# Kernel optimization log

Measured on AMD Instinct MI355X. Metric: run time of the kernel, lower is better.

The kernel has to match this reference:

```python
"""One layer of a bidirectional hybrid encoder trunk (Hymba-style parallel head groups).

Layer (pre-RMSNorm everywhere, shared residual stream):
  x = x + 1/2 * SwiGLU_1(RMSNorm(x))                      # macaron first half-step FFN
  h = RMSNorm(x); P = h @ W_in                            # ONE combined projection
  P -> [A: q,k,v for 8 dilated-attention heads | B: q,k,v for 8 differential heads]
  A: QK-norm + partial rotary, LongNet mixture of dilated sliding windows
     (128,1),(512,4),(2048,16), centred, keys gathered by stride,
     per-pattern outputs combined by their softmax denominators
  B: QK-norm + partial rotary, differential attention softmax(Q1K1) - lam*softmax(Q2K2)
  per-head output RMS norms, concat over head groups, ONE output projection W_out
  x = x + mix
  x = x + 1/2 * SwiGLU_2(RMSNorm(x))                      # macaron second half-step FFN

Input x: (BATCH, SEQ, D_MODEL) float32. Output: (BATCH, SEQ, D_MODEL).
"""
import jax, jax.numpy as jnp
from jax import lax
import numpy as np

D_MODEL = 2048
BATCH = 2
SEQ = 4096
DEPTH = 1

HEAD_DIM = 128
MIX_WIDTH = D_MODEL
A_WIDTH = MIX_WIDTH // 2
B_WIDTH = MIX_WIDTH - A_WIDTH
A_HEADS = A_WIDTH // HEAD_DIM
B_SUB_DIM = HEAD_DIM // 2
B_HEADS = B_WIDTH // (2 * B_SUB_DIM)
B_VDIM = 2 * B_SUB_DIM
IN_WIDTH = 3 * A_WIDTH + 3 * B_WIDTH
D_FF = 5632
ROPE_THETA = 500000.0
ROPE_FRACTION = 4
DILATED_PATTERNS = ((128, 1), (512, 4), (2048, 16))
Q_BLOCK = 128
EPS = 1e-6


def rms_norm(x, g):
    x32 = x.astype(jnp.float32)
    y = x32 * lax.rsqrt(jnp.mean(x32 * x32, axis=-1, keepdims=True) + EPS)
    return (y * g.astype(jnp.float32)).astype(x.dtype)


def swiglu_ffn(x, g, w_in, w_out):
    h = rms_norm(x, g)
    gate, up = jnp.split(h @ w_in, 2, axis=-1)
    return (jax.nn.silu(gate) * up) @ w_out


def partial_rope(x):
    S, hd = x.shape[1], x.shape[-1]
    rd = hd // ROPE_FRACTION
    half = rd // 2
    inv = ROPE_THETA ** (-jnp.arange(0, rd, 2, dtype=jnp.float32) / rd)
    ang = jnp.arange(S, dtype=jnp.float32)[:, None] * inv[None, :]
    bshape = (S,) + (1,) * (x.ndim - 3) + (half,)
    cos = jnp.cos(ang).reshape(bshape).astype(x.dtype)
    sin = jnp.sin(ang).reshape(bshape).astype(x.dtype)
    x1, x2, xp = x[..., :half], x[..., half:rd], x[..., rd:]
    return jnp.concatenate([x1 * cos - x2 * sin, x2 * cos + x1 * sin, xp], axis=-1)


def dilated_offsets():
    offs = []
    for window, dil in DILATED_PATTERNS:
        half = window // (2 * dil)
        offs.append(dil * jnp.arange(-half, half + 1, dtype=jnp.int32))
    return offs


def dilated_mixture_attention(q, k, v):
    B, H, S, hd = q.shape
    scale = hd ** -0.5
    offsets = dilated_offsets()

    def block(i):
        start = i * Q_BLOCK
        qb = lax.dynamic_slice_in_dim(q, start, Q_BLOCK, axis=2)
        pos = start + jnp.arange(Q_BLOCK, dtype=jnp.int32)
        outs, lses = [], []
        for offs in offsets:
            kpos = pos[:, None] + offs[None, :]
            valid = (kpos >= 0) & (kpos < S)
            idx = jnp.clip(kpos, 0, S - 1)
            kg = k[:, :, idx]
            vg = v[:, :, idx]
            s = jnp.einsum('bhqd,bhqkd->bhqk', qb, kg).astype(jnp.float32) * scale
            s = jnp.where(valid[None, None], s, -jnp.inf)
            lse = jax.nn.logsumexp(s, axis=-1)
            p = jnp.exp(s - lse[..., None])
            outs.append(jnp.einsum('bhqk,bhqkd->bhqd', p.astype(v.dtype), vg))
            lses.append(lse)
        o = jnp.stack(outs, axis=3)
        w = jax.nn.softmax(jnp.stack(lses, axis=-1), axis=-1)
        return jnp.einsum('bhqg,bhqgd->bhqd', w.astype(v.dtype), o)

    out = lax.map(block, jnp.arange(S // Q_BLOCK))
    return out.transpose(1, 2, 0, 3, 4).reshape(B, H, S, hd)


def differential_attention(q, k, v, lam):
    B, H, S = q.shape[:3]
    scale = q.shape[-1] ** -0.5

    def block(i):
        qb = lax.dynamic_slice_in_dim(q, i * Q_BLOCK, Q_BLOCK, axis=2)
        s = jnp.einsum('bhqcd,bhkcd->bhcqk', qb, k).astype(jnp.float32) * scale
        p = jax.nn.softmax(s, axis=-1)
        a = p[:, :, 0] - lam * p[:, :, 1]
        return jnp.einsum('bhqk,bhkd->bhqd', a.astype(v.dtype), v)

    out = lax.map(block, jnp.arange(S // Q_BLOCK))
    return out.transpose(1, 2, 0, 3, 4).reshape(B, H, S, v.shape[-1])


def hybrid_layer(x, layer_idx, ffn1_norm, ffn1_w_in, ffn1_w_out, mix_norm, w_in,
                 a_q_norm, a_k_norm, b_q_norm, b_k_norm,
                 lambda_q1, lambda_k1, lambda_q2, lambda_k2,
                 a_out_norm, b_out_norm, w_out, ffn2_norm, ffn2_w_in, ffn2_w_out):
    B, S, _ = x.shape
    x = x + 0.5 * swiglu_ffn(x, ffn1_norm, ffn1_w_in, ffn1_w_out)

    h = rms_norm(x, mix_norm)
    proj = h @ w_in
    a_q, a_k, a_v, b_q, b_k, b_v = jnp.split(
        proj, np.cumsum([A_WIDTH] * 3 + [B_WIDTH] * 2).tolist(), axis=-1)

    a_q = partial_rope(rms_norm(a_q.reshape(B, S, A_HEADS, HEAD_DIM), a_q_norm))
    a_k = partial_rope(rms_norm(a_k.reshape(B, S, A_HEADS, HEAD_DIM), a_k_norm))
    a_v = a_v.reshape(B, S, A_HEADS, HEAD_DIM)
    a_o = dilated_mixture_attention(a_q.transpose(0, 2, 1, 3), a_k.transpose(0, 2, 1, 3),
                                    a_v.transpose(0, 2, 1, 3))
    a_o = rms_norm(a_o, a_out_norm)

    b_q = partial_rope(rms_norm(b_q.reshape(B, S, B_HEADS, 2, B_SUB_DIM), b_q_norm))
    b_k = partial_rope(rms_norm(b_k.reshape(B, S, B_HEADS, 2, B_SUB_DIM), b_k_norm))
    b_v = b_v.reshape(B, S, B_HEADS, B_VDIM)
    lambda_init = 0.8 - 0.6 * float(np.exp(-0.3 * layer_idx))
    lam = (jnp.exp(jnp.sum(lambda_q1.astype(jnp.float32) * lambda_k1.astype(jnp.float32)))
           - jnp.exp(jnp.sum(lambda_q2.astype(jnp.float32) * lambda_k2.astype(jnp.float32)))
           + lambda_init)
    b_o = differential_attention(b_q.transpose(0, 2, 1, 3, 4), b_k.transpose(0, 2, 1, 3, 4),
                                 b_v.transpose(0, 2, 1, 3), lam)
    b_o = rms_norm(b_o, b_out_norm) * (1.0 - lambda_init)

    mixed = jnp.concatenate([a_o.transpose(0, 2, 1, 3).reshape(B, S, A_WIDTH),
                             b_o.transpose(0, 2, 1, 3).reshape(B, S, B_WIDTH)], axis=-1)
    x = x + mixed @ w_out

    x = x + 0.5 * swiglu_ffn(x, ffn2_norm, ffn2_w_in, ffn2_w_out)
    return x


def setup_inputs(seed: int = 0) -> dict:
    key = jax.random.key(seed)
    ks = jax.random.split(key, 20)
    f32 = jnp.float32

    def nrm(k, shape, scale):
        return jax.random.normal(k, shape, f32) * scale

    def gain(k, shape):
        return 1.0 + 0.02 * jax.random.normal(k, shape, f32)

    return {
        "x": jax.random.normal(ks[0], (BATCH, SEQ, D_MODEL), f32),
        "ffn1_norm": gain(ks[1], (DEPTH, D_MODEL)),
        "ffn1_w_in": nrm(ks[2], (DEPTH, D_MODEL, 2 * D_FF), D_MODEL ** -0.5),
        "ffn1_w_out": nrm(ks[3], (DEPTH, D_FF, D_MODEL), D_FF ** -0.5),
        "mix_norm": gain(ks[4], (DEPTH, D_MODEL)),
        "w_in": nrm(ks[5], (DEPTH, D_MODEL, IN_WIDTH), D_MODEL ** -0.5),
        "a_q_norm": gain(ks[6], (DEPTH, HEAD_DIM)),
        "a_k_norm": gain(ks[7], (DEPTH, HEAD_DIM)),
        "b_q_norm": gain(ks[8], (DEPTH, B_SUB_DIM)),
        "b_k_norm": gain(ks[9], (DEPTH, B_SUB_DIM)),
        "lambda_q1": nrm(ks[10], (DEPTH, B_SUB_DIM), 0.1),
        "lambda_k1": nrm(ks[11], (DEPTH, B_SUB_DIM), 0.1),
        "lambda_q2": nrm(ks[12], (DEPTH, B_SUB_DIM), 0.1),
        "lambda_k2": nrm(ks[13], (DEPTH, B_SUB_DIM), 0.1),
        "a_out_norm": gain(ks[14], (DEPTH, HEAD_DIM)),
        "b_out_norm": gain(ks[15], (DEPTH, B_VDIM)),
        "w_out": nrm(ks[16], (DEPTH, MIX_WIDTH, D_MODEL), MIX_WIDTH ** -0.5),
        "ffn2_norm": gain(ks[17], (DEPTH, D_MODEL)),
        "ffn2_w_in": nrm(ks[18], (DEPTH, D_MODEL, 2 * D_FF), D_MODEL ** -0.5),
        "ffn2_w_out": nrm(ks[19], (DEPTH, D_FF, D_MODEL), D_FF ** -0.5),
    }


def reference(x, ffn1_norm, ffn1_w_in, ffn1_w_out, mix_norm, w_in,
              a_q_norm, a_k_norm, b_q_norm, b_k_norm,
              lambda_q1, lambda_k1, lambda_q2, lambda_k2,
              a_out_norm, b_out_norm, w_out, ffn2_norm, ffn2_w_in, ffn2_w_out):
    for l in range(DEPTH):
        x = hybrid_layer(x, l, ffn1_norm[l], ffn1_w_in[l], ffn1_w_out[l], mix_norm[l], w_in[l],
                         a_q_norm[l], a_k_norm[l], b_q_norm[l], b_k_norm[l],
                         lambda_q1[l], lambda_k1[l], lambda_q2[l], lambda_k2[l],
                         a_out_norm[l], b_out_norm[l], w_out[l],
                         ffn2_norm[l], ffn2_w_in[l], ffn2_w_out[l])
    return x
```

## Files before the change

### kernel.hip

```cpp
#include <hip/hip_runtime.h>
#include <hip/hip_cooperative_groups.h>
#include <cstdio>
#include <cstdint>
#include <cmath>
namespace cg = cooperative_groups;
namespace pg8 {
#define PG8_LAS __attribute__((address_space(3)))
typedef unsigned short bf16_t;
typedef short bf16x8 __attribute__((ext_vector_type(8)));
typedef float f32x4 __attribute__((ext_vector_type(4)));
typedef unsigned u32x4 __attribute__((ext_vector_type(4)));
constexpr int BM = 256, BK = 64, HALF = 128, HTB = HALF * BK * 2  , STAGE_BYTES = 8 * HTB, NXCD = 8, WGM = 8;

__host__ __device__ __forceinline__ int lds_byte(int r, int c) { const int st = (r >> 4) * 2 + (c >> 5), rr = r & 15, cc = c & 31, ob = rr * 64 + cc * 2; return st * 1024 + (ob ^ (((ob >> 9) & 1) << 5)); }
__host__ __device__ __forceinline__ void stage_rc(int b, int& R, int& C) { const int st = b / 1024, sb = b % 1024, swz = sb ^ (((sb >> 9) & 1) << 5); R = (st >> 1) * 16 + swz / 64; C = (st & 1) * 32 + (swz % 64) / 2; }
__host__ __device__ __forceinline__ int perm32(int rho) { const int n = rho >> 4, i = rho & 15; return 8 * (i >> 2) + 4 * n + (i & 3); }

struct Unit { int pm, pn; };
struct Gemm { const bf16_t* A; const bf16_t* Bt; int M, N, K, ld; };

struct StaticOrder {
    int nM, nN, nwg, G, c;
    __host__ __device__ void init(int M, int N, int G_, int c_) { nM = M / BM; nN = N / BM; nwg = nM * nN; G = G_; c = c_; }
    __host__ __device__ bool next(int i, Unit& u) const {
        const long L = (long)i * G + c; if (L >= nwg) return false;
        int wgid = (int)L; { const int q = nwg / NXCD, r = nwg % NXCD, xcd = wgid % NXCD, off = wgid / NXCD; wgid = (xcd < r ? xcd * (q + 1) : r * (q + 1) + (xcd - r) * q) + off; }
        const int nig = WGM * nN, gid = wgid / nig, fm = gid * WGM, gsz = (nM - fm) < WGM ? (nM - fm) : WGM;
        u.pm = fm + ((wgid % nig) % gsz); u.pn = (wgid % nig) / gsz; return true;
    }
    __device__ __forceinline__ void a_ready(const Unit&) const {}
    __device__ __forceinline__ void done(const Unit&) const {}
};

__device__ __forceinline__ unsigned cvt_pk_bf16(float lo, float hi) { unsigned r; asm volatile("v_cvt_pk_bf16_f32 %0, %1, %2" : "=v"(r) : "v"(lo), "v"(hi)); return r; }
typedef float f32x2 __attribute__((ext_vector_type(2)));

typedef unsigned u32x2 __attribute__((ext_vector_type(2)));
constexpr int LDK = 2176, LDQ = 6272;
__device__ __forceinline__ float fast_silu(float g) { return g * __builtin_amdgcn_rcpf(1.0f + __expf(-g)); }

struct EpiSwiGLU {
    static constexpr bool PERM = true, AFTER_DRAIN = false;
    bf16_t* O; int ldc; const float* rowss;
    __device__ __forceinline__ void operator()(f32x4 (&acc)[2][2][4][2], const Unit& u, int wr, int wc, int fr, int fq) const {
        const int row0 = u.pm * BM + wr * 64 + fr; const int col0 = u.pn * HALF + wc * 32 + 8 * fq;
#pragma unroll
        for (int ai = 0; ai < 2; ++ai)
#pragma unroll
            for (int m = 0; m < 4; ++m) {
                const int row = row0 + ai * HALF + m * 16;
                float rs = 1.0f; if (rowss) rs = __builtin_amdgcn_rsqf(rowss[row] * (1.0f / 2048.0f) + 1e-6f);
                f32x4 g0 = acc[ai][0][m][0] * rs, g1 = acc[ai][0][m][1] * rs, u0 = acc[ai][1][m][0] * rs, u1 = acc[ai][1][m][1] * rs;
                u32x4 w;
                w.x = cvt_pk_bf16(fast_silu(g0[0]) * u0[0], fast_silu(g0[1]) * u0[1]); w.y = cvt_pk_bf16(fast_silu(g0[2]) * u0[2], fast_silu(g0[3]) * u0[3]);
                w.z = cvt_pk_bf16(fast_silu(g1[0]) * u1[0], fast_silu(g1[1]) * u1[1]); w.w = cvt_pk_bf16(fast_silu(g1[2]) * u1[2], fast_silu(g1[3]) * u1[3]);
                *(u32x4*)(O + (size_t)row * ldc + col0) = w;
            }
    }
};

template <bool NORMOUT> struct EpiResid {
    static constexpr bool PERM = false, AFTER_DRAIN = false;
    const float* base; float* out; float alpha; bf16_t* xn; const float* gain; float* rowss;
    __device__ __forceinline__ void operator()(f32x4 (&acc)[2][2][4][2], const Unit& u, int wr, int wc, int fr, int fq) const {
        const int row0 = u.pm * BM + wr * 64 + fr; const int col0 = u.pn * BM + wc * 32 + 4 * fq;
        f32x4 gv[2][2];
        if (NORMOUT) {
#pragma unroll
            for (int bj = 0; bj < 2; ++bj)
#pragma unroll
                for (int n = 0; n < 2; ++n) gv[bj][n] = *(const f32x4*)(gain + col0 + bj * HALF + n * 16);
        }
#pragma unroll
        for (int ai = 0; ai < 2; ++ai)
#pragma unroll
            for (int m = 0; m < 4; ++m) {
                const int row = row0 + ai * HALF + m * 16; const size_t off = (size_t)row * 2048 + col0; float ss = 0.f;
#pragma unroll
                for (int bj = 0; bj < 2; ++bj)
#pragma unroll
                    for (int n = 0; n < 2; ++n) {
                        const f32x4 b = *(const f32x4*)(base + off + bj * HALF + n * 16);
                        const f32x4 o = b + acc[ai][bj][m][n] * alpha;
                        *(f32x4*)(out + off + bj * HALF + n * 16) = o;
                        if (NORMOUT) {
                            ss += (o[0] * o[0] + o[1] * o[1]) + (o[2] * o[2] + o[3] * o[3]);
                            const f32x4 t = o * gv[bj][n]; u32x2 w; w.x = cvt_pk_bf16(t[0], t[1]); w.y = cvt_pk_bf16(t[2], t[3]);
                            *(u32x2*)(xn + (size_t)row * LDK + col0 + bj * HALF + n * 16) = w;
                        }
                    }
                if (NORMOUT) { ss += __shfl_xor(ss, 16); ss += __shfl_xor(ss, 32); if (fq == 0) atomicAdd(rowss + row, ss); }
                asm volatile("" ::: "memory");
            }
    }
};

struct EpiQKV {
    static constexpr bool PERM = false, AFTER_DRAIN = false;
    bf16_t* O; const float* rowss; const float* gtab;
    const float* ropeA; const float* ropeB;
    PG8_LAS float* xch;
    __device__ __forceinline__ void operator()(f32x4 (&acc)[2][2][4][2], const Unit& u, int wr, int wc, int fr, int fq) const {
        asm volatile("" : "+v"(fr), "+v"(fq));
        const int region = u.pn >> 2;
        const int row0 = u.pm * BM + wr * 64 + fr;
#pragma unroll
        for (int ai = 0; ai < 2; ++ai)
#pragma unroll
            for (int m = 0; m < 4; ++m) {
                const float rs = __builtin_amdgcn_rsqf(rowss[row0 + ai * HALF + m * 16] * (1.0f / 2048.0f) + 1e-6f);
#pragma unroll
                for (int bj = 0; bj < 2; ++bj)
#pragma unroll
                    for (int n = 0; n < 2; ++n) acc[ai][bj][m][n] = acc[ai][bj][m][n] * rs;
            }
        const bool isv = (region == 2) || (region == 5);
        if (!isv) {
            const bool isA = region < 2;
#pragma unroll
            for (int ai = 0; ai < 2; ++ai)
#pragma unroll
                for (int m = 0; m < 4; ++m)
#pragma unroll
                    for (int bj = 0; bj < 2; ++bj) {
                        const f32x4 a = acc[ai][bj][m][0], b = acc[ai][bj][m][1];
                        float s = ((a[0] * a[0] + a[1] * a[1]) + (a[2] * a[2] + a[3] * a[3])) + ((b[0] * b[0] + b[1] * b[1]) + (b[2] * b[2] + b[3] * b[3]));
                        s += __shfl_xor(s, 16); s += __shfl_xor(s, 32);
                        if (fq == 0) xch[((ai * HALF + wr * 64 + m * 16 + fr) * 2 + bj) * 4 + wc] = s;
                    }
            asm volatile("s_waitcnt lgkmcnt(0)" ::: "memory"); __builtin_amdgcn_s_barrier(); asm volatile("" ::: "memory");
            const float* gptr = gtab + (region < 2 ? region : region - 1) * 128;
            const int dbase = isA ? wc * 32 : (wc & 1) * 32;
            f32x4 gv[2]; gv[0] = *(const f32x4*)(gptr + dbase + 4 * fq); gv[1] = *(const f32x4*)(gptr + dbase + 16 + 4 * fq);
            const float qs = region == 0 ? (0.08838834764831845f * 1.4426950408889634f) : (region == 3 ? (0.125f * 1.4426950408889634f) : 1.0f);
#pragma unroll
            for (int ai = 0; ai < 2; ++ai)
#pragma unroll
                for (int m = 0; m < 4; ++m) {
                    const int rl = ai * HALF + wr * 64 + m * 16 + fr; const int spos = (u.pm * BM + rl) & 4095;
#pragma unroll
                    for (int bj = 0; bj < 2; ++bj) {
                        const f32x4 p = *(const PG8_LAS f32x4*)(xch + (rl * 2 + bj) * 4);
                        float rn;
                        if (isA) rn = __builtin_amdgcn_rsqf(((p[0] + p[1]) + (p[2] + p[3])) * (1.0f / 128.0f) + 1e-6f);
                        else rn = __builtin_amdgcn_rsqf(((wc < 2) ? (p[0] + p[1]) : (p[2] + p[3])) * (1.0f / 64.0f) + 1e-6f);
                        f32x4 v0 = acc[ai][bj][m][0] * rn * gv[0], v1 = acc[ai][bj][m][1] * rn * gv[1];
                        if (isA) {
                            if (wc == 0) {
                                const f32x4 cs = *(const f32x4*)(ropeA + spos * 16 + 4 * fq), sn = *(const f32x4*)(ropeA + 4096 * 16 + spos * 16 + 4 * fq);
                                const f32x4 x1 = v0, x2 = v1; v0 = x1 * cs - x2 * sn; v1 = x2 * cs + x1 * sn;
                            }
                        } else {
                            if ((wc & 1) == 0) {
                                const f32x4 cs = *(const f32x4*)(ropeB + spos * 8 + 4 * (fq & 1)), sn = *(const f32x4*)(ropeB + 4096 * 8 + spos * 8 + 4 * (fq & 1));
                                f32x4 pt; pt[0] = __shfl_xor(v0[0], 32); pt[1] = __shfl_xor(v0[1], 32); pt[2] = __shfl_xor(v0[2], 32); pt[3] = __shfl_xor(v0[3], 32);
                                v0 = (fq < 2) ? (v0 * cs - pt * sn) : (v0 * cs + pt * sn);
                            }
                        }
                        acc[ai][bj][m][0] = v0 * qs; acc[ai][bj][m][1] = v1 * qs;
                    }
                }
        }
        const int col0 = u.pn * BM + wc * 32 + 4 * fq;
#pragma unroll
        for (int ai = 0; ai < 2; ++ai)
#pragma unroll
            for (int m = 0; m < 4; ++m) { bf16_t* rowp = O + (size_t)(row0 + ai * HALF + m * 16) * LDQ + col0;
#pragma unroll
                for (int bj = 0; bj < 2; ++bj)
#pragma unroll
                    for (int n = 0; n < 2; ++n) { const f32x4 v = acc[ai][bj][m][n]; u32x2 w; w.x = cvt_pk_bf16(v[0], v[1]); w.y = cvt_pk_bf16(v[2], v[3]); *(u32x2*)(rowp + bj * HALF + n * 16) = w; } }
    }
};
template <class Epi, class Sched, bool ALIGN_EPI = false, bool SP2 = false>
__device__ __forceinline__ void gemm_phase(PG8_LAS unsigned char* lds, const Gemm g, const Sched& S, const Epi& E) {
    int tid_ = threadIdx.x; asm volatile("" : "+v"(tid_));
    const int tid = tid_, wid = __builtin_amdgcn_readfirstlane(tid >> 6), lane = tid & 63, wr = wid >> 2, wc = wid & 3, fr = lane & 15, fq = lane >> 4;
    const int K = g.ld, nt = g.K / BK;
    unsigned voffA[2], voffB[2];
#pragma unroll
    for (int i = 0; i < 2; ++i) { int R, C; stage_rc(tid * 16 + i * 8192, R, C); const int Rb = Epi::PERM ? ((R & ~31) + perm32(R & 31)) : R;
        voffA[i] = (unsigned)(R * K + C) * 2u; voffB[i] = (unsigned)(Rb * K + C) * 2u; }
    const size_t kstep = (size_t)(BK * 2);
    const size_t hstep = (size_t)HALF * K * 2;
    const size_t tstep = 2 * hstep;
    const unsigned ldsw = (unsigned)wid * 1024u;
    const int aoff = lds_byte(wr * 64 + fr, fq * 8), boff = lds_byte(wc * 32 + fr, fq * 8);
#define PG8_SA(b, h) (((b) * 2 + (h)) * HTB)
#define PG8_SB(b, h) ((4 + (b) * 2 + (h)) * HTB)
#define PG8_STAGE(bufoff, gbase, voff) do { _Pragma("unroll") for (int _i = 0; _i < 2; ++_i) \
        __builtin_amdgcn_global_load_lds((const unsigned*)((const char*)(gbase) + (voff)[_i]), (PG8_LAS unsigned*)(lds + (bufoff) + ldsw + _i * 8192), 16, 0, 0); } while (0)
#define PG8_LDA(dst, b, h) do { _Pragma("unroll") for (int m = 0; m < 4; ++m) _Pragma("unroll") for (int k = 0; k < 2; ++k) dst[m][k] = *(const PG8_LAS bf16x8*)(lds + PG8_SA(b, h) + aoff + m * 2048 + k * 1024); } while (0)
#define PG8_LDB(dst, b, h) do { _Pragma("unroll") for (int n = 0; n < 2; ++n) _Pragma("unroll") for (int k = 0; k < 2; ++k) dst[n][k] = *(const PG8_LAS bf16x8*)(lds + PG8_SB(b, h) + boff + n * 2048 + k * 1024); } while (0)
#define PG8_MMA(ai, bj, At, Bt) do { __builtin_amdgcn_s_setprio(1); _Pragma("unroll") for (int m = 0; m < 4; ++m) _Pragma("unroll") for (int n = 0; n < 2; ++n) _Pragma("unroll") for (int k = 0; k < 2; ++k) \
        acc[ai][bj][m][n] = __builtin_amdgcn_mfma_f32_16x16x32_bf16(Bt[n][k], At[m][k], acc[ai][bj][m][n], 0, 0, 0); __builtin_amdgcn_s_setprio(0); } while (0)
#define PG8_WAIT_V(n) asm volatile("s_waitcnt vmcnt(" #n ")" ::: "memory")
#define PG8_WAIT_L(n) asm volatile("s_waitcnt lgkmcnt(" #n ")" ::: "memory")
#define PG8_BAR __builtin_amdgcn_s_barrier()
#define PG8_SCHED __builtin_amdgcn_sched_barrier(0)
    Unit cur, nxt; int ui = 0;
    if (!S.next(0, cur)) return;
    f32x4 acc[2][2][4][2];
#pragma unroll
    for (int a = 0; a < 2; ++a)
#pragma unroll
        for (int b = 0; b < 2; ++b)
#pragma unroll
            for (int m = 0; m < 4; ++m)
#pragma unroll
                for (int n = 0; n < 2; ++n) acc[a][b][m][n] = (f32x4){0.f, 0.f, 0.f, 0.f};
    bf16x8 At[4][2], B0[2][2], B1[2][2];
    const char* cA = (const char*)g.A + (size_t)cur.pm * tstep; const char* cB = (const char*)g.Bt + (size_t)cur.pn * tstep;
    S.a_ready(cur);
    if constexpr (SP2) {
        PG8_STAGE(PG8_SB(0, 0), cB, voffB); PG8_STAGE(PG8_SB(0, 1), cB + hstep, voffB); PG8_STAGE(PG8_SA(0, 0), cA, voffA); PG8_STAGE(PG8_SA(0, 1), cA + hstep, voffA);
        if (wr == 1) PG8_BAR;
        PG8_WAIT_V(2); PG8_BAR;
        PG8_STAGE(PG8_SB(1, 0), cB + kstep, voffB); PG8_STAGE(PG8_SA(1, 0), cA + kstep, voffA); PG8_STAGE(PG8_SB(1, 1), cB + hstep + kstep, voffB);
        PG8_WAIT_V(6); PG8_BAR;
    } else {
        PG8_STAGE(PG8_SB(0, 0), cB, voffB); PG8_STAGE(PG8_SA(0, 0), cA, voffA); PG8_STAGE(PG8_SB(0, 1), cB + hstep, voffB); PG8_STAGE(PG8_SA(0, 1), cA + hstep, voffA);
        if (wr == 1) PG8_BAR;
        PG8_WAIT_V(4); PG8_BAR;
        PG8_STAGE(PG8_SB(1, 0), cB + kstep, voffB); PG8_STAGE(PG8_SA(1, 0), cA + kstep, voffA); PG8_STAGE(PG8_SB(1, 1), cB + hstep + kstep, voffB);
        PG8_WAIT_V(6); PG8_BAR;
    }
    for (;;) {
        const bool has_next = S.next(ui + 1, nxt);
        const char* nA = has_next ? (const char*)g.A + (size_t)nxt.pm * tstep : cA; const char* nB = has_next ? (const char*)g.Bt + (size_t)nxt.pn * tstep : cB;
        for (int t = 0; t < nt; t += 2) {
            const bool last = (t == nt - 2);
            const char* a1 = cA + (size_t)(t + 1) * kstep;
            const char* a2 = last ? nA : cA + (size_t)(t + 2) * kstep; const char* b2 = last ? nB : cB + (size_t)(t + 2) * kstep;
            const char* a3 = a2 + kstep; const char* b3 = b2 + kstep;
            if (last && has_next) S.a_ready(nxt);
            if constexpr (SP2) {
            PG8_LDB(B0, 0, 0); PG8_LDB(B1, 0, 1); PG8_SCHED; PG8_LDA(At, 0, 0); PG8_STAGE(PG8_SA(1, 1), a1 + hstep, voffA);
            PG8_WAIT_V(8); PG8_WAIT_L(0); PG8_BAR; PG8_MMA(0, 0, At, B0); PG8_MMA(0, 1, At, B1); PG8_BAR; PG8_SCHED;
            PG8_LDA(At, 0, 1); PG8_STAGE(PG8_SB(0, 0), b2, voffB); PG8_STAGE(PG8_SB(0, 1), b2 + hstep, voffB); PG8_STAGE(PG8_SA(0, 0), a2, voffA);
            PG8_WAIT_V(8); PG8_WAIT_L(0); PG8_BAR; PG8_MMA(1, 0, At, B0); PG8_MMA(1, 1, At, B1); PG8_BAR; PG8_SCHED;
            PG8_LDB(B0, 1, 0); PG8_LDB(B1, 1, 1); PG8_SCHED; PG8_LDA(At, 1, 0); PG8_STAGE(PG8_SA(0, 1), a2 + hstep, voffA);
            PG8_WAIT_V(8); PG8_WAIT_L(0); PG8_BAR; PG8_MMA(0, 0, At, B0); PG8_MMA(0, 1, At, B1); PG8_BAR; PG8_SCHED;
            PG8_LDA(At, 1, 1); PG8_STAGE(PG8_SB(1, 0), b3, voffB); PG8_STAGE(PG8_SB(1, 1), b3 + hstep, voffB); PG8_STAGE(PG8_SA(1, 0), a3, voffA);
            PG8_WAIT_V(8); PG8_WAIT_L(0); PG8_BAR; PG8_MMA(1, 0, At, B0); PG8_MMA(1, 1, At, B1); PG8_BAR; PG8_SCHED;
            } else {
            PG8_LDB(B0, 0, 0); PG8_SCHED; PG8_LDA(At, 0, 0); PG8_STAGE(PG8_SA(1, 1), a1 + hstep, voffA);
            PG8_WAIT_L(8); PG8_BAR; PG8_WAIT_L(0); PG8_MMA(0, 0, At, B0); PG8_BAR; PG8_SCHED;
            PG8_LDB(B1, 0, 1); PG8_STAGE(PG8_SB(0, 0), b2, voffB);
            PG8_BAR; PG8_WAIT_L(0); PG8_MMA(0, 1, At, B1); PG8_BAR;
            PG8_LDA(At, 0, 1); PG8_STAGE(PG8_SA(0, 0), a2, voffA);
            PG8_BAR; PG8_WAIT_L(0); PG8_MMA(1, 0, At, B0); PG8_BAR; PG8_SCHED;
            PG8_STAGE(PG8_SB(0, 1), b2 + hstep, voffB);
            PG8_WAIT_V(6); PG8_BAR; PG8_MMA(1, 1, At, B1); PG8_BAR;
            PG8_LDB(B0, 1, 0); PG8_SCHED; PG8_LDA(At, 1, 0); PG8_STAGE(PG8_SA(0, 1), a2 + hstep, voffA);
            PG8_WAIT_L(8); PG8_BAR; PG8_WAIT_L(0); PG8_MMA(0, 0, At, B0); PG8_BAR; PG8_SCHED;
            PG8_LDB(B1, 1, 1); PG8_STAGE(PG8_SB(1, 0), b3, voffB);
            PG8_BAR; PG8_WAIT_L(0); PG8_MMA(0, 1, At, B1); PG8_BAR;
            PG8_LDA(At, 1, 1); PG8_STAGE(PG8_SA(1, 0), a3, voffA);
            PG8_BAR; PG8_WAIT_L(0); PG8_MMA(1, 0, At, B0); PG8_BAR; PG8_SCHED;
            PG8_STAGE(PG8_SB(1, 1), b3 + hstep, voffB);
            PG8_WAIT_V(6); PG8_BAR; PG8_MMA(1, 1, At, B1); PG8_BAR;
            }
        }
        if constexpr (ALIGN_EPI) { if (wr == 0) PG8_BAR; }
        if constexpr (!Epi::AFTER_DRAIN) { E(acc, cur, wr, wc, fr, fq); S.done(cur); }
        if (!has_next) break;
#pragma unroll
        for (int a = 0; a < 2; ++a)
#pragma unroll
            for (int b = 0; b < 2; ++b)
#pragma unroll
                for (int m = 0; m < 4; ++m)
#pragma unroll
                    for (int n = 0; n < 2; ++n) acc[a][b][m][n] = (f32x4){0.f, 0.f, 0.f, 0.f};
        cur = nxt; cA = nA; cB = nB; ++ui;
        if constexpr (ALIGN_EPI) { if (wr == 1) PG8_BAR; }
    }
    PG8_WAIT_V(0);
    if constexpr (!ALIGN_EPI) { if (wr == 0) PG8_BAR; }
    PG8_BAR;
    if constexpr (Epi::AFTER_DRAIN) { E.fused(acc, cur, wr, wc, fr, fq, lds, wid, lane); S.done(cur); }
#undef PG8_SA
#undef PG8_SB
#undef PG8_STAGE
#undef PG8_LDA
#undef PG8_LDB
#undef PG8_MMA
#undef PG8_WAIT_V
#undef PG8_WAIT_L
#undef PG8_BAR
#undef PG8_SCHED
}
}

namespace att {
#define LAS __attribute__((address_space(3)))
typedef unsigned short bf16_t;
typedef short bf16x8 __attribute__((ext_vector_type(8)));
typedef short s16x4 __attribute__((ext_vector_type(4)));
typedef short v4i16_t __attribute__((ext_vector_type(4)));
typedef float f32x16 __attribute__((ext_vector_type(16)));
typedef float f32x4 __attribute__((ext_vector_type(4)));
typedef unsigned u32x4 __attribute__((ext_vector_type(4)));
typedef unsigned u32x2 __attribute__((ext_vector_type(2)));
typedef float f32x2_t __attribute__((ext_vector_type(2))); typedef __bf16 bf16x2_t __attribute__((ext_vector_type(2)));
constexpr int SEQ = 4096, INW = 6272, DMODEL = 2176;
constexpr int KP = 272, VP = 320;
constexpr int DIFF_TILE = 64 * KP + 64 * VP;
constexpr int DIL_WAVE = 32 * KP + 32 * VP;
__device__ __forceinline__ unsigned cvtpk(float lo, float hi) { f32x2_t v = {lo, hi}; bf16x2_t b = __builtin_convertvector(v, bf16x2_t); return __builtin_bit_cast(unsigned, b); }
__device__ __forceinline__ int crow(int r, int hi) { return (r & 3) + 8 * (r >> 2) + 4 * hi; }
__device__ __forceinline__ s16x4 vtr(const LAS char* p) { return __builtin_bit_cast(s16x4, __builtin_amdgcn_ds_read_tr16_b64_v4i16((LAS v4i16_t*)p)); }
__device__ __forceinline__ bf16x8 packp(const f32x16& p, int s) {
    u32x4 w; w.x = cvtpk(p[8 * s], p[8 * s + 1]); w.y = cvtpk(p[8 * s + 2], p[8 * s + 3]); w.z = cvtpk(p[8 * s + 4], p[8 * s + 5]); w.w = cvtpk(p[8 * s + 6], p[8 * s + 7]);
    return __builtin_bit_cast(bf16x8, w);
}
#define MFMA32(a, b, c) __builtin_amdgcn_mfma_f32_32x32x16_bf16((a), (b), (c), 0, 0, 0)

__device__ __forceinline__ void diff_unit(LAS char* lds, const bf16_t* QKV, bf16_t* MIX, int b, int h, int qblk, float lam, float negM, const float* g_bout, int tid, int wid, int lane) {
    const int c = wid >> 2, r32 = lane & 31, hh = lane >> 5, cb = (lane >> 4) & 1, q_ = (lane & 15) >> 2, p_ = lane & 3;
    const size_t rowbase = (size_t)b * SEQ; const int q0 = qblk * 128 + (wid & 3) * 32;
    bf16x8 qf[4];
    { const bf16_t* qp = QKV + (rowbase + q0 + r32) * INW + 3072 + h * 128 + c * 64 + 8 * hh;
#pragma unroll
      for (int ks = 0; ks < 4; ++ks) qf[ks] = *(const bf16x8*)(qp + 16 * ks); }
    const int srow = tid >> 4, sch = tid & 15;
    const bf16_t* kg = QKV + (rowbase + srow) * INW + 4096 + h * 128 + sch * 8;
    const bf16_t* vg = kg + 1024;
    LAS char* kst = lds + srow * KP + sch * 16; LAS char* vst = lds + 64 * KP + srow * VP + sch * 16;
    f32x16 o[4];
#pragma unroll
    for (int i = 0; i < 4; ++i)
#pragma unroll
        for (int r = 0; r < 16; ++r) o[i][r] = 0.f;
    float lsum = 0.f;
    f32x16 negm;
#pragma unroll
    for (int r = 0; r < 16; ++r) negm[r] = negM;
    u32x4 kr0, kr1, vr0, vr1;
    kr0 = *(const u32x4*)(kg); kr1 = *(const u32x4*)(kg + (size_t)32 * INW); vr0 = *(const u32x4*)(vg); vr1 = *(const u32x4*)(vg + (size_t)32 * INW);
    *(LAS u32x4*)(kst) = kr0; *(LAS u32x4*)(kst + 32 * KP) = kr1; *(LAS u32x4*)(vst) = vr0; *(LAS u32x4*)(vst + 32 * VP) = vr1;
    __syncthreads();
    const int NT = SEQ / 64;
    const LAS char* kread = lds + r32 * KP + (c * 64 + 8 * hh) * 2;
    const LAS char* vread = lds + 64 * KP + (4 * hh + q_) * VP + (16 * cb + 4 * p_) * 2;
    for (int t = 0; t < NT; ++t) {
        const int cur = (t & 1) * DIFF_TILE, nxt = DIFF_TILE - cur;
        if (t + 1 < NT) { const size_t go = (size_t)(t + 1) * 64 * INW;
            kr0 = *(const u32x4*)(kg + go); kr1 = *(const u32x4*)(kg + go + (size_t)32 * INW); vr0 = *(const u32x4*)(vg + go); vr1 = *(const u32x4*)(vg + go + (size_t)32 * INW); }
        f32x16 p0 = negm, p1 = negm;
#pragma unroll
        for (int ks = 0; ks < 4; ++ks) {
            const bf16x8 k0 = *(const LAS bf16x8*)(kread + cur + ks * 32), k1 = *(const LAS bf16x8*)(kread + cur + 32 * KP + ks * 32);
            p0 = MFMA32(k0, qf[ks], p0); p1 = MFMA32(k1, qf[ks], p1);
        }
        float sa = 0.f, sb = 0.f;
#pragma unroll
        for (int r = 0; r < 16; ++r) { p0[r] = __builtin_amdgcn_exp2f(p0[r]); p1[r] = __builtin_amdgcn_exp2f(p1[r]); sa += p0[r]; sb += p1[r]; }
        lsum += sa + sb;
        bf16x8 pf[4]; pf[0] = packp(p0, 0); pf[1] = packp(p0, 1); pf[2] = packp(p1, 0); pf[3] = packp(p1, 1);
#pragma unroll
        for (int kst4 = 0; kst4 < 4; ++kst4)
#pragma unroll
            for (int db = 0; db < 4; ++db) {
                const LAS char* a = vread + cur + kst4 * 16 * VP + db * 64;
                const s16x4 lo = vtr(a), hi = vtr(a + 8 * VP);
                const bf16x8 vf = __builtin_shufflevector(lo, hi, 0, 1, 2, 3, 4, 5, 6, 7);
                o[db] = MFMA32(vf, pf[kst4], o[db]);
            }
        if (t + 1 < NT) { *(LAS u32x4*)(kst + nxt) = kr0; *(LAS u32x4*)(kst + nxt + 32 * KP) = kr1; *(LAS u32x4*)(vst + nxt) = vr0; *(LAS u32x4*)(vst + nxt + 32 * VP) = vr1; }
        __syncthreads();
    }
    lsum += __shfl_xor(lsum, 32);
    float inv = 1.0f / lsum; if (c == 1) inv *= lam;
    LAS float* X = (LAS float*)lds + (wid & 3) * 4096;
    if (c == 1) {
#pragma unroll
        for (int db = 0; db < 4; ++db)
#pragma unroll
            for (int r = 0; r < 16; ++r) X[(db * 32 + crow(r, hh)) * 32 + r32] = o[db][r] * inv;
    }
    __syncthreads();
    if (c == 0) {
        float ss = 0.f;
#pragma unroll
        for (int db = 0; db < 4; ++db)
#pragma unroll
            for (int r = 0; r < 16; ++r) { const float v = o[db][r] * inv - X[(db * 32 + crow(r, hh)) * 32 + r32]; o[db][r] = v; ss += v * v; }
        ss += __shfl_xor(ss, 32);
        const float rn = __builtin_amdgcn_rsqf(ss * (1.0f / 128.0f) + 1e-6f) * 0.8f;
        bf16_t* op = MIX + (rowbase + q0 + r32) * DMODEL + 1024 + h * 128;
#pragma unroll
        for (int db = 0; db < 4; ++db)
#pragma unroll
            for (int g4 = 0; g4 < 4; ++g4) { const int d0 = db * 32 + 8 * g4 + 4 * hh; const f32x4 gg = *(const f32x4*)(g_bout + d0);
                u32x2 w; w.x = cvtpk(o[db][4 * g4] * rn * gg[0], o[db][4 * g4 + 1] * rn * gg[1]); w.y = cvtpk(o[db][4 * g4 + 2] * rn * gg[2], o[db][4 * g4 + 3] * rn * gg[3]);
                *(u32x2*)(op + d0) = w; }
    }
    __syncthreads();
}

__device__ __forceinline__ void dil_unit(LAS char* wl, const bf16_t* QKV, bf16_t* MIX, int b, int h, int r16, int ib, float negM, const float* g_aout, int lane) {
    const int r32 = lane & 31, hh = lane >> 5, cb = (lane >> 4) & 1, q_ = (lane & 15) >> 2, p_ = lane & 3;
    const size_t rowbase = (size_t)b * SEQ;
    const int tq = r16 + 16 * (32 * ib + r32);
    bf16x8 qf[8];
    { const bf16_t* qp = QKV + (rowbase + tq) * INW + h * 128 + 8 * hh;
#pragma unroll
      for (int ks = 0; ks < 8; ++ks) qf[ks] = *(const bf16x8*)(qp + 16 * ks); }
    f32x16 o[4];
#pragma unroll
    for (int i = 0; i < 4; ++i)
#pragma unroll
        for (int r = 0; r < 16; ++r) o[i][r] = 0.f;
    float lsum = 0.f;
    f32x16 negm;
#pragma unroll
    for (int r = 0; r < 16; ++r) negm[r] = negM;
    const int lrow = lane >> 4, lch = lane & 15;
    const bf16_t* kvg = QKV + rowbase * INW + 1024 + h * 128 + lch * 8;
    LAS char* kst = wl + lrow * KP + lch * 16; LAS char* vst = wl + 32 * KP + lrow * VP + lch * 16;
    const LAS char* kread = wl + r32 * KP + 8 * hh * 2;
    const LAS char* vread = wl + 32 * KP + (4 * hh + q_) * VP + (16 * cb + 4 * p_) * 2;
    int klo0, khi0, klo1, khi1, klo2, khi2;
    { const int bq = 32 * ib;               int lo_i = bq - 64; if (lo_i < 0) lo_i = 0; klo0 = lo_i >> 5; khi0 = (bq + 31 + 64) >> 5;      if (khi0 > 7) khi0 = 7; }
    { const int bq = (r16 >> 2) + 128 * ib; int lo_i = bq - 64; if (lo_i < 0) lo_i = 0; klo1 = lo_i >> 5; khi1 = (bq + 31 * 4 + 64) >> 5;  if (khi1 > 31) khi1 = 31; }
    { const int bq = r16 + 512 * ib;        int lo_i = bq - 64; if (lo_i < 0) lo_i = 0; klo2 = lo_i >> 5; khi2 = (bq + 31 * 16 + 64) >> 5; if (khi2 > 127) khi2 = 127; }
    int pat = 0, kb = klo0;
    u32x4 kr[8], vr[8];
#define DIL_LOAD(PAT, KB) do { const int sh_ = 4 - 2 * (PAT); const int rc_ = r16 & ((1 << sh_) - 1); \
        _Pragma("unroll") for (int i = 0; i < 8; ++i) { const int tok = rc_ + ((32 * (KB) + lrow + 4 * i) << sh_); const bf16_t* gp = kvg + (size_t)tok * INW; kr[i] = *(const u32x4*)gp; vr[i] = *(const u32x4*)(gp + 1024); } } while (0)
    DIL_LOAD(pat, kb);
    for (;;) {
#pragma unroll
        for (int i = 0; i < 8; ++i) { *(LAS u32x4*)(kst + 4 * i * KP) = kr[i]; *(LAS u32x4*)(vst + 4 * i * VP) = vr[i]; }
        __builtin_amdgcn_fence(__ATOMIC_RELEASE, "wavefront"); __builtin_amdgcn_wave_barrier(); __builtin_amdgcn_fence(__ATOMIC_ACQUIRE, "wavefront");
        const int cpat = pat, ckb = kb;
        { const int hi_c = pat == 0 ? khi0 : (pat == 1 ? khi1 : khi2);
          if (kb < hi_c) ++kb; else { ++pat; kb = pat == 1 ? klo1 : klo2; } }
        const bool more = pat < 3;
        if (more) DIL_LOAD(pat, kb);
        const int sh = 4 - 2 * cpat, sq = 16 >> sh;
        const int qi = (r16 >> sh) + sq * 32 * ib + sq * r32;
        f32x16 p = negm;
#pragma unroll
        for (int ks = 0; ks < 8; ++ks) { const bf16x8 kf = *(const LAS bf16x8*)(kread + ks * 32); p = MFMA32(kf, qf[ks], p); }
        float sa = 0.f;
#pragma unroll
        for (int r = 0; r < 16; ++r) { const int dl = 32 * ckb + crow(r, hh) - qi; const float e = __builtin_amdgcn_exp2f(p[r]); const float pv = (dl <= 64 && dl >= -64) ? e : 0.f; p[r] = pv; sa += pv; }
        lsum += sa;
        bf16x8 pf[2]; pf[0] = packp(p, 0); pf[1] = packp(p, 1);
#pragma unroll
        for (int s = 0; s < 2; ++s)
#pragma unroll
            for (int db = 0; db < 4; ++db) {
                const LAS char* a = vread + s * 16 * VP + db * 64;
                const s16x4 lo = vtr(a), hi = vtr(a + 8 * VP);
                const bf16x8 vf = __builtin_shufflevector(lo, hi, 0, 1, 2, 3, 4, 5, 6, 7);
                o[db] = MFMA32(vf, pf[s], o[db]);
            }
        __builtin_amdgcn_fence(__ATOMIC_RELEASE, "wavefront"); __builtin_amdgcn_wave_barrier(); __builtin_amdgcn_fence(__ATOMIC_ACQUIRE, "wavefront");
        if (!more) break;
    }
#undef DIL_LOAD
    lsum += __shfl_xor(lsum, 32);
    const float inv = 1.0f / lsum; float ss = 0.f;
#pragma unroll
    for (int db = 0; db < 4; ++db)
#pragma unroll
        for (int r = 0; r < 16; ++r) { const float v = o[db][r] * inv; o[db][r] = v; ss += v * v; }
    ss += __shfl_xor(ss, 32);
    const float rn = __builtin_amdgcn_rsqf(ss * (1.0f / 128.0f) + 1e-6f);
    bf16_t* op = MIX + (rowbase + tq) * DMODEL + h * 128;
#pragma unroll
    for (int db = 0; db < 4; ++db)
#pragma unroll
        for (int g4 = 0; g4 < 4; ++g4) { const int d0 = db * 32 + 8 * g4 + 4 * hh; const f32x4 gg = *(const f32x4*)(g_aout + d0);
            u32x2 w; w.x = cvtpk(o[db][4 * g4] * rn * gg[0], o[db][4 * g4 + 1] * rn * gg[1]); w.y = cvtpk(o[db][4 * g4 + 2] * rn * gg[2], o[db][4 * g4 + 3] * rn * gg[3]);
            *(u32x2*)(op + d0) = w; }
}
}

constexpr int NWAVES = 8;
constexpr int DM = 2048, NBATCH = 2, SEQ = 4096, MROWS = NBATCH * SEQ, DFF = 5632, INW = 6144;
constexpr size_t MiB = 1u << 20;
constexpr size_t WS_CTL = 0;
constexpr size_t OFF_GTAB = 1 * MiB - 4096;
constexpr size_t OFF_BAR = 983040, BAR_BYTES = 16384;
constexpr size_t OFF_RS1 = 0, OFF_RS2 = 32768, OFF_ROPEA = 65536, OFF_ROPEB = OFF_ROPEA + 2 * 4096 * 16 * 4;
constexpr int LDK = pg8::LDK, LDQ = pg8::LDQ;
constexpr size_t WS_W1A = 1 * MiB, WS_W1B = WS_W1A + 47 * MiB, WS_WIN = WS_W1B + 22 * MiB, WS_WOUT = WS_WIN + 26 * MiB, WS_W2A = WS_WOUT + 9 * MiB, WS_W2B = WS_W2A + 47 * MiB;
constexpr size_t WS_XN = WS_W2B + 22 * MiB;
constexpr size_t WS_ACT = WS_XN + 34 * MiB;
constexpr size_t WS_MIX = WS_ACT + 98 * MiB;
constexpr size_t WS_END = WS_MIX + 34 * MiB;
constexpr int LDS_BYTES = 155648;
constexpr int XCH_OFF = 131072;
static_assert((size_t)11264 * LDK * 2 <= 47 * MiB && (size_t)6144 * LDK * 2 <= 26 * MiB && (size_t)2048 * LDK * 2 <= 9 * MiB && (size_t)8192 * LDK * 2 <= 34 * MiB && (size_t)8192 * LDQ * 2 <= 98 * MiB && att::INW == LDQ && att::DMODEL == LDK, "ws map");
static_assert(att::DIL_WAVE * 8 <= LDS_BYTES - 64 && 3456 * 4 <= BAR_BYTES && 2 * att::DIFF_TILE <= LDS_BYTES && XCH_OFF + 8192 <= LDS_BYTES, "LDS map");

#define LAS __attribute__((address_space(3)))
typedef unsigned short bf16;
typedef unsigned v4u __attribute__((ext_vector_type(4)));
typedef unsigned v2u __attribute__((ext_vector_type(2)));
typedef float f32x4 __attribute__((ext_vector_type(4)));
__device__ __forceinline__ unsigned f2bf(float f) { unsigned u = __builtin_bit_cast(unsigned, f); return (u + 0x7fffu + ((u >> 16) & 1u)) >> 16; }
__device__ __forceinline__ unsigned pk2(float lo, float hi) { return f2bf(lo) | (f2bf(hi) << 16); }
__device__ __forceinline__ float wave_sum(float v) {
#pragma unroll
    for (int o = 1; o < 64; o <<= 1) v += __shfl_xor(v, o);
    return v;
}
__device__ __forceinline__ float wave_max(float v) {
#pragma unroll
    for (int o = 1; o < 64; o <<= 1) v = fmaxf(v, __shfl_xor(v, o));
    return v;
}
template <bool GLU> __device__ __forceinline__ void p0_transpose_item(const float* W, int K, int N, bf16* WT, int ldw, LAS float* scr, int item, int lane) {
    const int nblk = N / 32, kb = item / nblk, nb = item % nblk, k0 = 64 * kb, n0 = 32 * nb;
    int r0 = n0;
    if (GLU) { const int half = N / 2; r0 = n0 < half ? (n0 >> 7) * 256 + (n0 & 127) : ((n0 - half) >> 7) * 256 + 128 + ((n0 - half) & 127); }
    const int rg = lane >> 3, c4 = lane & 7;
    f32x4 v[8];
    const float* src = W + (size_t)(k0 + rg) * N + n0 + 4 * c4;
#pragma unroll
    for (int i = 0; i < 8; ++i) v[i] = __builtin_nontemporal_load((const f32x4*)(src + (size_t)(8 * i) * N));
#pragma unroll
    for (int i = 0; i < 8; ++i) { LAS float* d = scr + (8 * i + rg) * 33 + 4 * c4; d[0] = v[i][0]; d[1] = v[i][1]; d[2] = v[i][2]; d[3] = v[i][3]; }
    asm volatile("s_waitcnt lgkmcnt(0)" ::: "memory");
    const int c = lane & 7;
#pragma unroll
    for (int j = 0; j < 4; ++j) { const int n = (lane >> 3) + 8 * j; const LAS float* s = scr + (8 * c) * 33 + n;
        v4u o; o.x = pk2(s[0 * 33], s[1 * 33]); o.y = pk2(s[2 * 33], s[3 * 33]); o.z = pk2(s[4 * 33], s[5 * 33]); o.w = pk2(s[6 * 33], s[7 * 33]);
        *(v4u*)(WT + (size_t)(r0 + n) * ldw + k0 + 8 * c) = o; }
    asm volatile("s_waitcnt lgkmcnt(0)" ::: "memory");
}

#define XB_TMO      128
#define XB_XCNT(j)  (256  + 64 * (j))
#define XB_XSUB(j)  (1280 + 64 * (j))
#define XB_XGEN(j)  (2304 + 64 * (j))
#define XB_TOP      3328
#define XB_TOPGEN   3392
#define XCD_BAR_WORDS 3456
#define XB_SPIN_CAP (1u << 18)

__device__ __forceinline__ unsigned xb_ld(unsigned* p)              { return __hip_atomic_load(p, __ATOMIC_RELAXED, __HIP_MEMORY_SCOPE_AGENT); }
__device__ __forceinline__ unsigned xb_add(unsigned* p, unsigned v) { return __hip_atomic_fetch_add(p, v, __ATOMIC_RELAXED, __HIP_MEMORY_SCOPE_AGENT); }
__device__ __forceinline__ unsigned xb_xcc_id() { return (unsigned)__builtin_amdgcn_s_getreg((3 << 11) | 20) & 0xFu; }
#define XB_SPIN(cond, bar) do { unsigned _sp = 0; while (cond) { __builtin_amdgcn_s_sleep(1); \
    if ((++_sp & 255u) == 0u) { if (xb_ld(&(bar)[XB_TMO])) break; if (_sp > XB_SPIN_CAP) { atomicAdd(&(bar)[XB_TMO], 1u); break; } } } } while (0)

struct XcdBarrier {
    unsigned* bar; unsigned x;
    volatile LAS unsigned* st;
};

__device__ __forceinline__ XcdBarrier xcd_barrier_post(unsigned* bar, volatile LAS unsigned* st) {
    XcdBarrier b; b.bar = bar; b.x = xb_xcc_id(); b.st = st;
    if (threadIdx.x == 0) (void)xb_add(&bar[XB_XCNT(b.x)], 1u);
    return b;
}
__device__ __forceinline__ void xcd_barrier_complete(unsigned* bar, unsigned x, unsigned& nloc, unsigned& nx) {
    const unsigned G = gridDim.x * gridDim.y * gridDim.z;
    unsigned sum, cnt, mine, sp = 0u;
    for (;;) {
        sum = 0u; cnt = 0u; mine = 0u;
#pragma unroll
        for (unsigned j = 0; j < 16; ++j) { const unsigned c = xb_ld(&bar[XB_XCNT(j)]); sum += c; cnt += (c > 0u) ? 1u : 0u; mine = (j == x) ? c : mine; }
        if (sum == G) break;
        __builtin_amdgcn_s_sleep(1);
        if ((++sp & 255u) == 0u) { if (xb_ld(&bar[XB_TMO])) break; if (sp > XB_SPIN_CAP) { atomicAdd(&bar[XB_TMO], 1u); break; } }
    }
    nloc = mine > 0u ? mine : 1u; nx = cnt > 0u ? cnt : 1u;
}

__device__ __forceinline__ void xcd_barrier(const XcdBarrier& b) {
    asm volatile("s_waitcnt vmcnt(0)" ::: "memory");
    __syncthreads();
    if (threadIdx.x == 0) {
        unsigned* bar = b.bar;
        __builtin_amdgcn_s_waitcnt(0);
        unsigned nloc = b.st[0], nx = b.st[1];
        if (nloc == 0u) { xcd_barrier_complete(bar, b.x, nloc, nx); b.st[0] = nloc; b.st[1] = nx; }
        const unsigned old = xb_add(&bar[XB_XSUB(b.x)], 1u);
        const unsigned gen = old / nloc;
        if (old + 1u == (gen + 1u) * nloc) {
            __builtin_amdgcn_fence(__ATOMIC_RELEASE, "agent");
            asm volatile("s_waitcnt vmcnt(0)" ::: "memory");
            const unsigned og = xb_add(&bar[XB_TOP], 1u);
            const unsigned tg = og / nx;
            if (og + 1u == (tg + 1u) * nx) xb_add(&bar[XB_TOPGEN], 1u);
            else XB_SPIN(xb_ld(&bar[XB_TOPGEN]) == tg, bar);
            __builtin_amdgcn_fence(__ATOMIC_ACQUIRE, "agent");
            xb_add(&bar[XB_XGEN(b.x)], 1u);
            asm volatile("s_waitcnt vmcnt(0)" ::: "memory");
        } else {
            XB_SPIN(xb_ld(&bar[XB_XGEN(b.x)]) == gen, bar);
            __builtin_amdgcn_fence(__ATOMIC_ACQUIRE, "agent");
            asm volatile("s_waitcnt vmcnt(0)" ::: "memory");
        }
    }
    __syncthreads();
}

struct Args {
    const float* in[20]; float* out; unsigned char* ws;
    float invA[16]; float invB[8];
};

__global__ void __launch_bounds__(NWAVES * 64) hybrid_fwd(Args args) {
    extern __shared__ __attribute__((aligned(16))) unsigned char lds_raw[];
    cg::grid_group grid = cg::this_grid();
    LAS unsigned char* lds = (LAS unsigned char*)lds_raw;
    const int tid = threadIdx.x, lane = tid & 63, wid = __builtin_amdgcn_readfirstlane(tid >> 6);
    const int G = gridDim.x, bx = blockIdx.x;
    unsigned char* ws = args.ws;
    volatile LAS unsigned* MISC = (volatile LAS unsigned*)(lds + LDS_BYTES - 64);
    if (tid < 16) MISC[tid] = 0u;
    __syncthreads();
    const XcdBarrier bar = xcd_barrier_post((unsigned*)(ws + OFF_BAR), MISC + 8);
    if (G == 0x7fffffff) grid.sync();
    const float* x = args.in[0];
    float* out = args.out;
    float* rowss1 = (float*)(ws + OFF_RS1); float* rowss2 = (float*)(ws + OFF_RS2);
    float* gtab = (float*)(ws + OFF_GTAB); float* ropeA = (float*)(ws + OFF_ROPEA); float* ropeB = (float*)(ws + OFF_ROPEB);
    bf16* W1A = (bf16*)(ws + WS_W1A); bf16* W1B = (bf16*)(ws + WS_W1B); bf16* WIN = (bf16*)(ws + WS_WIN); bf16* WOUT = (bf16*)(ws + WS_WOUT);
    bf16* W2A = (bf16*)(ws + WS_W2A); bf16* W2B = (bf16*)(ws + WS_W2B);
    bf16* XN = (bf16*)(ws + WS_XN); bf16* ACT = (bf16*)(ws + WS_ACT); bf16* QKV = (bf16*)(ws + WS_ACT); bf16* MIX = (bf16*)(ws + WS_MIX);

#ifndef REP_P0
#define REP_P0 1
#endif
#ifndef REP_DIFF
#define REP_DIFF 1
#endif
#ifndef REP_DIL
#define REP_DIL 1
#endif
#define REP_G1 1
#define REP_SHADOW 1
#define REP_G2 1
#define REP_G3 1
#define REP_G5 1
#define REP_G6 1
#define REP_G7 1
    for (int rep = 0; rep < REP_P0; ++rep) {
        LAS float* scr = (LAS float*)(lds + wid * 16384);
        const int gw = bx * NWAVES + wid, NGW = G * NWAVES;
        constexpr int I_FA = (DM / 64) * (2 * DFF / 32), I_FB = (DFF / 64) * (DM / 32), I_IN = (DM / 64) * (INW / 32), I_OUT = (DM / 64) * (DM / 32);
        for (int it = gw; it < I_FA; it += NGW) p0_transpose_item<true>(args.in[2], DM, 2 * DFF, W1A, LDK, scr, it, lane);
        const float* g1 = args.in[1];
        for (int m = gw; m < MROWS; m += NGW) {
            const f32x4* xr = (const f32x4*)(x + (size_t)m * DM) + lane; f32x4 v[8]; float s = 0.f;
#pragma unroll
            for (int j = 0; j < 8; ++j) { v[j] = xr[64 * j]; s += (v[j][0] * v[j][0] + v[j][1] * v[j][1]) + (v[j][2] * v[j][2] + v[j][3] * v[j][3]); }
            const float rstd = 1.0f / sqrtf(wave_sum(s) * (1.0f / DM) + 1e-6f);
            v2u* o8 = (v2u*)(XN + (size_t)m * LDK) + lane;
#pragma unroll
            for (int j = 0; j < 8; ++j) { const f32x4 g = *((const f32x4*)g1 + lane + 64 * j); v2u w; w.x = pk2(v[j][0] * rstd * g[0], v[j][1] * rstd * g[1]); w.y = pk2(v[j][2] * rstd * g[2], v[j][3] * rstd * g[3]); o8[64 * j] = w; }
        }
        const int gt = bx * (NWAVES * 64) + tid, NGT = G * NWAVES * 64;
        for (int i = gt; i < 2 * MROWS; i += NGT) rowss1[i] = 0.f;
        if (gt < 512) { const int t = gt >> 7, d = gt & 127; gtab[gt] = t == 0 ? args.in[6][d] : (t == 1 ? args.in[7][d] : (t == 2 ? args.in[8][d & 63] : args.in[9][d & 63])); }
        for (int i = gt; i < 4096 * 24; i += NGT) {
            const int s = i / 24, k = i % 24; const float inv = k < 16 ? args.invA[k] : args.invB[k - 16];
            const float ang = (float)s * inv; double rev = (double)ang * 0.15915494309189535; rev -= floor(rev);
            const float cs = __builtin_amdgcn_cosf((float)rev), sn = __builtin_amdgcn_sinf((float)rev);
            if (k < 16) { ropeA[s * 16 + k] = cs; ropeA[4096 * 16 + s * 16 + k] = sn; } else { ropeB[s * 8 + k - 16] = cs; ropeB[4096 * 8 + s * 8 + k - 16] = sn; }
        }
    }
    xcd_barrier(bar);

    { pg8::Gemm g{XN, W1A, MROWS, 2 * DFF, DM, LDK}; pg8::StaticOrder S; S.init(MROWS, 2 * DFF, G, bx);
      pg8::EpiSwiGLU E{ACT, DFF, nullptr};
      for (int rep = 0; rep < REP_G1; ++rep)
      pg8::gemm_phase<pg8::EpiSwiGLU, pg8::StaticOrder, true, true>(lds, g, S, E); }
    {
        constexpr int NU = (MROWS / 256) * (2 * DFF / 256);
        const int rounds = (NU + G - 1) / G; int first_idle = NU - (rounds - 1) * G, nidle = G - first_idle;
        if (nidle <= 0) { first_idle = 0; nidle = G; }
        if (bx >= first_idle) {
            LAS float* scr = (LAS float*)(lds + wid * 16384);
            const int gw = (bx - first_idle) * NWAVES + wid, NGW = nidle * NWAVES;
            constexpr int I_FA = (DM / 64) * (2 * DFF / 32), I_FB = (DFF / 64) * (DM / 32), I_IN = (DM / 64) * (INW / 32), I_OUT = (DM / 64) * (DM / 32);
            constexpr int NITEMS = I_FA + 2 * I_FB + I_IN + I_OUT;
            for (int rep = 0; rep < REP_SHADOW; ++rep)
            for (int it = gw; it < NITEMS; it += NGW) {
                int r = it;
                if (r < I_FB) { p0_transpose_item<false>(args.in[3], DFF, DM, W1B, DFF, scr, r, lane); continue; } r -= I_FB;
                if (r < I_IN) { p0_transpose_item<false>(args.in[5], DM, INW, WIN, LDK, scr, r, lane); continue; } r -= I_IN;
                if (r < I_OUT) { p0_transpose_item<false>(args.in[16], DM, DM, WOUT, LDK, scr, r, lane); continue; } r -= I_OUT;
                if (r < I_FA) { p0_transpose_item<true>(args.in[18], DM, 2 * DFF, W2A, LDK, scr, r, lane); continue; } r -= I_FA;
                p0_transpose_item<false>(args.in[19], DFF, DM, W2B, DFF, scr, r, lane);
            }
        }
    }
    xcd_barrier(bar);
    { pg8::Gemm g{ACT, W1B, MROWS, DM, DFF, DFF}; pg8::StaticOrder S; S.init(MROWS, DM, G, bx);
      if (REP_G2 > 1) { pg8::EpiResid<true> E2{x, out, 0.5f, XN, args.in[4], (float*)(ws + 900000)}; pg8::gemm_phase<pg8::EpiResid<true>, pg8::StaticOrder, true, true>(lds, g, S, E2); }
      pg8::EpiResid<true> E{x, out, 0.5f, XN, args.in[4], rowss1};
      pg8::gemm_phase<pg8::EpiResid<true>, pg8::StaticOrder, true, true>(lds, g, S, E); }
    xcd_barrier(bar);
    { pg8::Gemm g{XN, WIN, MROWS, INW, DM, LDK}; pg8::StaticOrder S; S.init(MROWS, INW, G, bx);
      pg8::EpiQKV E{QKV, rowss1, gtab, ropeA, ropeB, (LAS float*)(lds + XCH_OFF)};
      for (int rep = 0; rep < REP_G3; ++rep)
      pg8::gemm_phase<pg8::EpiQKV, pg8::StaticOrder, true, true>(lds, g, S, E); }
    xcd_barrier(bar);
    {
        const float L2E = 1.4426950408889634f;
        float gq = fmaxf(fabsf(args.in[6][lane]), fabsf(args.in[6][lane + 64])), gk = fmaxf(fabsf(args.in[7][lane]), fabsf(args.in[7][lane + 64]));
        const float negMA = -1.02f * 11.313708498984761f * wave_max(gq) * wave_max(gk) * L2E;
        const float negMB = -1.02f * 8.0f * wave_max(fabsf(args.in[8][lane])) * wave_max(fabsf(args.in[9][lane])) * L2E;
        const float lam = __expf(wave_sum(args.in[10][lane] * args.in[11][lane])) - __expf(wave_sum(args.in[12][lane] * args.in[13][lane])) + 0.2f;
        for (int rep = 0; rep < REP_DIFF; ++rep)
        for (int u = bx; u < 512; u += G) {
            const int bh = u >> 5, qblk = u & 31;
            att::diff_unit((LAS char*)lds, QKV, MIX, bh >> 3, bh & 7, qblk, lam, negMB, args.in[15], tid, wid, lane);
        }
        for (int rep = 0; rep < REP_DIL; ++rep)
        for (int wu = bx * NWAVES + wid; wu < 2048; wu += G * NWAVES) {
            const int ib = wu & 7, r16 = (wu >> 3) & 15, h = (wu >> 7) & 7, b = wu >> 10;
            att::dil_unit((LAS char*)lds + wid * att::DIL_WAVE, QKV, MIX, b, h, r16, ib, negMA, args.in[14], lane);
        }
    }
    xcd_barrier(bar);
    { pg8::Gemm g{MIX, WOUT, MROWS, DM, DM, LDK}; pg8::StaticOrder S; S.init(MROWS, DM, G, bx);
      if (REP_G5 > 1) { pg8::EpiResid<true> E2{out, (float*)(ws + WS_W1A), 1.0f, XN, args.in[17], (float*)(ws + 900000)}; pg8::gemm_phase<pg8::EpiResid<true>, pg8::StaticOrder, true, true>(lds, g, S, E2); }
      pg8::EpiResid<true> E{out, out, 1.0f, XN, args.in[17], rowss2};
      pg8::gemm_phase<pg8::EpiResid<true>, pg8::StaticOrder, true, true>(lds, g, S, E); }
    xcd_barrier(bar);
    { pg8::Gemm g{XN, W2A, MROWS, 2 * DFF, DM, LDK}; pg8::StaticOrder S; S.init(MROWS, 2 * DFF, G, bx);
      pg8::EpiSwiGLU E{ACT, DFF, rowss2};
      for (int rep = 0; rep < REP_G6; ++rep)
      pg8::gemm_phase<pg8::EpiSwiGLU, pg8::StaticOrder, true, true>(lds, g, S, E); }
    xcd_barrier(bar);
    { pg8::Gemm g{ACT, W2B, MROWS, DM, DFF, DFF}; pg8::StaticOrder S; S.init(MROWS, DM, G, bx);
      if (REP_G7 > 1) { pg8::EpiResid<false> E2{out, (float*)(ws + WS_W1A), 0.5f, nullptr, nullptr, nullptr}; pg8::gemm_phase<pg8::EpiResid<false>, pg8::StaticOrder, true, true>(lds, g, S, E2); }
      pg8::EpiResid<false> E{out, out, 0.5f, nullptr, nullptr, nullptr};
      pg8::gemm_phase<pg8::EpiResid<false>, pg8::StaticOrder, true, true>(lds, g, S, E); }
}

extern "C" void kernel_launch(void* const* d_in, const int* in_sizes, int n_in, void* d_out, int out_size, void* d_ws, size_t ws_size, hipStream_t stream) {
    static int grid = 0;
    if (grid == 0) {
        if (n_in != 20 || in_sizes[0] != MROWS * DM || out_size != MROWS * DM || ws_size < WS_END) {
            fprintf(stderr, "kernel_launch: unexpected shapes (n_in %d, in0 %d, out %d, ws %zu < %zu)\n", n_in, n_in > 0 ? in_sizes[0] : -1, out_size, ws_size, (size_t)WS_END); grid = -1; return; }
        int dev = 0, cus = 0, per_cu = 0;
        (void)hipGetDevice(&dev); (void)hipDeviceGetAttribute(&cus, hipDeviceAttributeMultiprocessorCount, dev);
        if (hipFuncSetAttribute((const void*)hybrid_fwd, hipFuncAttributeMaxDynamicSharedMemorySize, LDS_BYTES) != hipSuccess) { fprintf(stderr, "kernel_launch: hipFuncSetAttribute failed\n"); grid = -1; return; }
        if (hipOccupancyMaxActiveBlocksPerMultiprocessor(&per_cu, (const void*)hybrid_fwd, NWAVES * 64, LDS_BYTES) != hipSuccess || per_cu < 1) { fprintf(stderr, "kernel_launch: occupancy query says %d\n", per_cu); per_cu = 1; }
        (void)hipGetLastError();
        grid = cus * per_cu;
    }
    if (grid < 0) return;
    Args a{};
    for (int i = 0; i < 20; ++i) a.in[i] = (const float*)d_in[i];
    a.out = (float*)d_out; a.ws = (unsigned char*)d_ws;
    for (int i = 0; i < 16; ++i) a.invA[i] = (float)pow(500000.0, -(double)i / 16.0);
    for (int i = 0; i < 8; ++i) a.invB[i] = (float)pow(500000.0, -(double)i / 8.0);
    if (hipMemsetAsync((char*)d_ws + OFF_BAR, 0, BAR_BYTES, stream) != hipSuccess) { fprintf(stderr, "kernel_launch: memset failed\n"); return; }
    void* kargs[] = {&a};
    hipError_t e = hipLaunchCooperativeKernel((const void*)hybrid_fwd, dim3(grid), dim3(NWAVES * 64), kargs, LDS_BYTES, stream);
    if (e != hipSuccess) fprintf(stderr, "kernel_launch: cooperative launch failed: %s (grid %d)\n", hipGetErrorString(e), grid);
}
```

Before: 1.567 ms.

## Widen diff-attention key tiles, prefetch residual loads, move W2B transpose into idle slot

Differential attention now processes 128-key tiles per iteration instead of 64. The next tile's K and V global loads are interleaved with the QK and PV MFMAs so fewer loop iterations and barriers are needed, at the cost of doubled LDS per tile. The residual epilogue batch-loads base values ahead of use. Weight transposes are restructured into two-item pipelined loops, and the W2B transpose is moved to idle blocks after the second FFN-in GEMM. Lane and wave IDs are now supplied through opaque helpers and ds_bpermute shuffles to influence register and scalar allocation.

Result: no change. 1.542 ms (-1.6%).

```diff
diff --git a/kernel.hip b/kernel.hip
--- a/kernel.hip
+++ b/kernel.hip
@@ -4,6 +4,8 @@
 #include <cstdint>
 #include <cmath>
 namespace cg = cooperative_groups;
+__device__ __forceinline__ int lane_opaque() { unsigned z = 0u; asm volatile("" : "+v"(z)); return (int)__builtin_amdgcn_mbcnt_hi(~0u, __builtin_amdgcn_mbcnt_lo(~0u, z)); }
+__device__ __forceinline__ float shflx(float v, int mask, int lane) { return __builtin_bit_cast(float, __builtin_amdgcn_ds_bpermute((lane ^ mask) << 2, __builtin_bit_cast(int, v))); }
 namespace pg8 {
 #define PG8_LAS __attribute__((address_space(3)))
 typedef unsigned short bf16_t;
@@ -61,7 +63,7 @@
 
 template <bool NORMOUT> struct EpiResid {
     static constexpr bool PERM = false, AFTER_DRAIN = false;
-    const float* base; float* out; float alpha; bf16_t* xn; const float* gain; float* rowss;
+    const float* base; float* out; bf16_t* xn; const float* gain; float* rowss; float alpha;
     __device__ __forceinline__ void operator()(f32x4 (&acc)[2][2][4][2], const Unit& u, int wr, int wc, int fr, int fq) const {
         const int row0 = u.pm * BM + wr * 64 + fr; const int col0 = u.pn * BM + wc * 32 + 4 * fq;
         f32x4 gv[2][2];
@@ -72,7 +74,14 @@
                 for (int n = 0; n < 2; ++n) gv[bj][n] = *(const f32x4*)(gain + col0 + bj * HALF + n * 16);
         }
 #pragma unroll
-        for (int ai = 0; ai < 2; ++ai)
+        for (int ai = 0; ai < 2; ++ai) {
+            f32x4 bpre[4][2][2];
+#pragma unroll
+            for (int m = 0; m < 4; ++m) { const size_t off = (size_t)(row0 + ai * HALF + m * 16) * 2048 + col0;
+#pragma unroll
+                for (int bj = 0; bj < 2; ++bj)
+#pragma unroll
+                    for (int n = 0; n < 2; ++n) bpre[m][bj][n] = *(const f32x4*)(base + off + bj * HALF + n * 16); }
 #pragma unroll
             for (int m = 0; m < 4; ++m) {
                 const int row = row0 + ai * HALF + m * 16; const size_t off = (size_t)row * 2048 + col0; float ss = 0.f;
@@ -80,8 +89,7 @@
                 for (int bj = 0; bj < 2; ++bj)
 #pragma unroll
                     for (int n = 0; n < 2; ++n) {
-                        const f32x4 b = *(const f32x4*)(base + off + bj * HALF + n * 16);
-                        const f32x4 o = b + acc[ai][bj][m][n] * alpha;
+                        const f32x4 o = bpre[m][bj][n] + acc[ai][bj][m][n] * alpha;
                         *(f32x4*)(out + off + bj * HALF + n * 16) = o;
                         if (NORMOUT) {
                             ss += (o[0] * o[0] + o[1] * o[1]) + (o[2] * o[2] + o[3] * o[3]);
@@ -89,9 +97,10 @@
                             *(u32x2*)(xn + (size_t)row * LDK + col0 + bj * HALF + n * 16) = w;
                         }
                     }
-                if (NORMOUT) { ss += __shfl_xor(ss, 16); ss += __shfl_xor(ss, 32); if (fq == 0) atomicAdd(rowss + row, ss); }
-                asm volatile("" ::: "memory");
-            }
+                if (NORMOUT) { ss += shflx(ss, 16, fq * 16 + fr); ss += shflx(ss, 32, fq * 16 + fr); if (fq == 0) atomicAdd(rowss + row, ss); }
+            }
+            asm volatile("" ::: "memory");
+        }
     }
 };
 
@@ -125,7 +134,7 @@
                     for (int bj = 0; bj < 2; ++bj) {
                         const f32x4 a = acc[ai][bj][m][0], b = acc[ai][bj][m][1];
                         float s = ((a[0] * a[0] + a[1] * a[1]) + (a[2] * a[2] + a[3] * a[3])) + ((b[0] * b[0] + b[1] * b[1]) + (b[2] * b[2] + b[3] * b[3]));
-                        s += __shfl_xor(s, 16); s += __shfl_xor(s, 32);
+                        s += shflx(s, 16, fq * 16 + fr); s += shflx(s, 32, fq * 16 + fr);
                         if (fq == 0) xch[((ai * HALF + wr * 64 + m * 16 + fr) * 2 + bj) * 4 + wc] = s;
                     }
             asm volatile("s_waitcnt lgkmcnt(0)" ::: "memory"); __builtin_amdgcn_s_barrier(); asm volatile("" ::: "memory");
@@ -153,7 +162,7 @@
                         } else {
                             if ((wc & 1) == 0) {
                                 const f32x4 cs = *(const f32x4*)(ropeB + spos * 8 + 4 * (fq & 1)), sn = *(const f32x4*)(ropeB + 4096 * 8 + spos * 8 + 4 * (fq & 1));
-                                f32x4 pt; pt[0] = __shfl_xor(v0[0], 32); pt[1] = __shfl_xor(v0[1], 32); pt[2] = __shfl_xor(v0[2], 32); pt[3] = __shfl_xor(v0[3], 32);
+                                f32x4 pt; pt[0] = shflx(v0[0], 32, fq * 16 + fr); pt[1] = shflx(v0[1], 32, fq * 16 + fr); pt[2] = shflx(v0[2], 32, fq * 16 + fr); pt[3] = shflx(v0[3], 32, fq * 16 + fr);
                                 v0 = (fq < 2) ? (v0 * cs - pt * sn) : (v0 * cs + pt * sn);
                             }
                         }
@@ -173,9 +182,9 @@
     }
 };
 template <class Epi, class Sched, bool ALIGN_EPI = false, bool SP2 = false>
-__device__ __forceinline__ void gemm_phase(PG8_LAS unsigned char* lds, const Gemm g, const Sched& S, const Epi& E) {
-    int tid_ = threadIdx.x; asm volatile("" : "+v"(tid_));
-    const int tid = tid_, wid = __builtin_amdgcn_readfirstlane(tid >> 6), lane = tid & 63, wr = wid >> 2, wc = wid & 3, fr = lane & 15, fq = lane >> 4;
+__device__ __forceinline__ void gemm_phase(PG8_LAS unsigned char* lds, const Gemm g, const Sched& S, const Epi& E, const int wid_s) {
+    const int lane_ = lane_opaque();
+    const int tid = wid_s * 64 + lane_, wid = wid_s, lane = tid & 63, wr = wid >> 2, wc = wid & 3, fr = lane & 15, fq = lane >> 4;
     const int K = g.ld, nt = g.K / BK;
     unsigned voffA[2], voffB[2];
 #pragma unroll
@@ -306,7 +315,7 @@
 typedef float f32x2_t __attribute__((ext_vector_type(2))); typedef __bf16 bf16x2_t __attribute__((ext_vector_type(2)));
 constexpr int SEQ = 4096, INW = 6272, DMODEL = 2176;
 constexpr int KP = 272, VP = 320;
-constexpr int DIFF_TILE = 64 * KP + 64 * VP;
+constexpr int DIFF_TILE = 128 * KP + 128 * VP;
 constexpr int DIL_WAVE = 32 * KP + 32 * VP;
 __device__ __forceinline__ unsigned cvtpk(float lo, float hi) { f32x2_t v = {lo, hi}; bf16x2_t b = __builtin_convertvector(v, bf16x2_t); return __builtin_bit_cast(unsigned, b); }
 __device__ __forceinline__ int crow(int r, int hi) { return (r & 3) + 8 * (r >> 2) + 4 * hi; }
@@ -327,7 +336,7 @@
     const int srow = tid >> 4, sch = tid & 15;
     const bf16_t* kg = QKV + (rowbase + srow) * INW + 4096 + h * 128 + sch * 8;
     const bf16_t* vg = kg + 1024;
-    LAS char* kst = lds + srow * KP + sch * 16; LAS char* vst = lds + 64 * KP + srow * VP + sch * 16;
+    LAS char* kst = lds + srow * KP + sch * 16; LAS char* vst = lds + 128 * KP + srow * VP + sch * 16;
     f32x16 o[4];
 #pragma unroll
     for (int i = 0; i < 4; ++i)
@@ -337,28 +346,41 @@
     f32x16 negm;
 #pragma unroll
     for (int r = 0; r < 16; ++r) negm[r] = negM;
-    u32x4 kr0, kr1, vr0, vr1;
-    kr0 = *(const u32x4*)(kg); kr1 = *(const u32x4*)(kg + (size_t)32 * INW); vr0 = *(const u32x4*)(vg); vr1 = *(const u32x4*)(vg + (size_t)32 * INW);
-    *(LAS u32x4*)(kst) = kr0; *(LAS u32x4*)(kst + 32 * KP) = kr1; *(LAS u32x4*)(vst) = vr0; *(LAS u32x4*)(vst + 32 * VP) = vr1;
+    u32x4 kr[4], vr[4];
+#pragma unroll
+    for (int i = 0; i < 4; ++i) { kr[i] = *(const u32x4*)(kg + (size_t)(32 * i) * INW); vr[i] = *(const u32x4*)(vg + (size_t)(32 * i) * INW); }
+#pragma unroll
+    for (int i = 0; i < 4; ++i) { *(LAS u32x4*)(kst + 32 * i * KP) = kr[i]; *(LAS u32x4*)(vst + 32 * i * VP) = vr[i]; }
     __syncthreads();
-    const int NT = SEQ / 64;
+    const int NT = SEQ / 128;
     const LAS char* kread = lds + r32 * KP + (c * 64 + 8 * hh) * 2;
-    const LAS char* vread = lds + 64 * KP + (4 * hh + q_) * VP + (16 * cb + 4 * p_) * 2;
+    const LAS char* vread = lds + 128 * KP + (4 * hh + q_) * VP + (16 * cb + 4 * p_) * 2;
     for (int t = 0; t < NT; ++t) {
         const int cur = (t & 1) * DIFF_TILE, nxt = DIFF_TILE - cur;
-        if (t + 1 < NT) { const size_t go = (size_t)(t + 1) * 64 * INW;
-            kr0 = *(const u32x4*)(kg + go); kr1 = *(const u32x4*)(kg + go + (size_t)32 * INW); vr0 = *(const u32x4*)(vg + go); vr1 = *(const u32x4*)(vg + go + (size_t)32 * INW); }
-        f32x16 p0 = negm, p1 = negm;
+        const size_t go = (size_t)(t + 1) * 128 * INW; const bool more = t + 1 < NT;
+        if (more) {
+#pragma unroll
+            for (int i = 0; i < 4; ++i) kr[i] = *(const u32x4*)(kg + go + (size_t)(32 * i) * INW); }
+        f32x16 pA0 = negm, pA1 = negm, pB0 = negm, pB1 = negm;
 #pragma unroll
         for (int ks = 0; ks < 4; ++ks) {
             const bf16x8 k0 = *(const LAS bf16x8*)(kread + cur + ks * 32), k1 = *(const LAS bf16x8*)(kread + cur + 32 * KP + ks * 32);
-            p0 = MFMA32(k0, qf[ks], p0); p1 = MFMA32(k1, qf[ks], p1);
-        }
+            pA0 = MFMA32(k0, qf[ks], pA0); pA1 = MFMA32(k1, qf[ks], pA1);
+        }
+#pragma unroll
+        for (int ks = 0; ks < 4; ++ks) {
+            const bf16x8 k0 = *(const LAS bf16x8*)(kread + cur + 64 * KP + ks * 32), k1 = *(const LAS bf16x8*)(kread + cur + 96 * KP + ks * 32);
+            pB0 = MFMA32(k0, qf[ks], pB0); pB1 = MFMA32(k1, qf[ks], pB1);
+        }
+        if (more) {
+#pragma unroll
+            for (int i = 0; i < 4; ++i) *(LAS u32x4*)(kst + nxt + 32 * i * KP) = kr[i];
+#pragma unroll
+            for (int i = 0; i < 4; ++i) kr[i] = *(const u32x4*)(vg + go + (size_t)(32 * i) * INW); }
         float sa = 0.f, sb = 0.f;
 #pragma unroll
-        for (int r = 0; r < 16; ++r) { p0[r] = __builtin_amdgcn_exp2f(p0[r]); p1[r] = __builtin_amdgcn_exp2f(p1[r]); sa += p0[r]; sb += p1[r]; }
-        lsum += sa + sb;
-        bf16x8 pf[4]; pf[0] = packp(p0, 0); pf[1] = packp(p0, 1); pf[2] = packp(p1, 0); pf[3] = packp(p1, 1);
+        for (int r = 0; r < 16; ++r) { pA0[r] = __builtin_amdgcn_exp2f(pA0[r]); pA1[r] = __builtin_amdgcn_exp2f(pA1[r]); sa += pA0[r]; sb += pA1[r]; }
+        bf16x8 pf[4]; pf[0] = packp(pA0, 0); pf[1] = packp(pA0, 1); pf[2] = packp(pA1, 0); pf[3] = packp(pA1, 1);
 #pragma unroll
         for (int kst4 = 0; kst4 < 4; ++kst4)
 #pragma unroll
@@ -368,17 +390,34 @@
                 const bf16x8 vf = __builtin_shufflevector(lo, hi, 0, 1, 2, 3, 4, 5, 6, 7);
                 o[db] = MFMA32(vf, pf[kst4], o[db]);
             }
-        if (t + 1 < NT) { *(LAS u32x4*)(kst + nxt) = kr0; *(LAS u32x4*)(kst + nxt + 32 * KP) = kr1; *(LAS u32x4*)(vst + nxt) = vr0; *(LAS u32x4*)(vst + nxt + 32 * VP) = vr1; }
+#pragma unroll
+        for (int r = 0; r < 16; ++r) { pB0[r] = __builtin_amdgcn_exp2f(pB0[r]); pB1[r] = __builtin_amdgcn_exp2f(pB1[r]); sa += pB0[r]; sb += pB1[r]; }
+        lsum += sa + sb;
+        pf[0] = packp(pB0, 0); pf[1] = packp(pB0, 1); pf[2] = packp(pB1, 0); pf[3] = packp(pB1, 1);
+#pragma unroll
+        for (int kst4 = 0; kst4 < 4; ++kst4)
+#pragma unroll
+            for (int db = 0; db < 4; ++db) {
+                const LAS char* a = vread + cur + (64 + kst4 * 16) * VP + db * 64;
+                const s16x4 lo = vtr(a), hi = vtr(a + 8 * VP);
+                const bf16x8 vf = __builtin_shufflevector(lo, hi, 0, 1, 2, 3, 4, 5, 6, 7);
+                o[db] = MFMA32(vf, pf[kst4], o[db]);
+            }
+        if (more) {
+#pragma unroll
+            for (int i = 0; i < 4; ++i) *(LAS u32x4*)(vst + nxt + 32 * i * VP) = kr[i]; }
         __syncthreads();
     }
-    lsum += __shfl_xor(lsum, 32);
+    const int lane_e = lane_opaque();
+    lsum += shflx(lsum, 32, lane_e);
     float inv = 1.0f / lsum; if (c == 1) inv *= lam;
+    const int r32e = lane_e & 31, hhe = lane_e >> 5;
     LAS float* X = (LAS float*)lds + (wid & 3) * 4096;
     if (c == 1) {
 #pragma unroll
         for (int db = 0; db < 4; ++db)
 #pragma unroll
-            for (int r = 0; r < 16; ++r) X[(db * 32 + crow(r, hh)) * 32 + r32] = o[db][r] * inv;
+            for (int r = 0; r < 16; ++r) X[(db * 32 + crow(r, hhe)) * 32 + r32e] = o[db][r] * inv;
     }
     __syncthreads();
     if (c == 0) {
@@ -386,14 +425,14 @@
 #pragma unroll
         for (int db = 0; db < 4; ++db)
 #pragma unroll
-            for (int r = 0; r < 16; ++r) { const float v = o[db][r] * inv - X[(db * 32 + crow(r, hh)) * 32 + r32]; o[db][r] = v; ss += v * v; }
-        ss += __shfl_xor(ss, 32);
+            for (int r = 0; r < 16; ++r) { const float v = o[db][r] * inv - X[(db * 32 + crow(r, hhe)) * 32 + r32e]; o[db][r] = v; ss += v * v; }
+        ss += shflx(ss, 32, lane_e);
         const float rn = __builtin_amdgcn_rsqf(ss * (1.0f / 128.0f) + 1e-6f) * 0.8f;
-        bf16_t* op = MIX + (rowbase + q0 + r32) * DMODEL + 1024 + h * 128;
+        bf16_t* op = MIX + (rowbase + q0 + r32e) * DMODEL + 1024 + h * 128;
 #pragma unroll
         for (int db = 0; db < 4; ++db)
 #pragma unroll
-            for (int g4 = 0; g4 < 4; ++g4) { const int d0 = db * 32 + 8 * g4 + 4 * hh; const f32x4 gg = *(const f32x4*)(g_bout + d0);
+            for (int g4 = 0; g4 < 4; ++g4) { const int d0 = db * 32 + 8 * g4 + 4 * hhe; const f32x4 gg = *(const f32x4*)(g_bout + d0);
                 u32x2 w; w.x = cvtpk(o[db][4 * g4] * rn * gg[0], o[db][4 * g4 + 1] * rn * gg[1]); w.y = cvtpk(o[db][4 * g4 + 2] * rn * gg[2], o[db][4 * g4 + 3] * rn * gg[3]);
                 *(u32x2*)(op + d0) = w; }
     }
@@ -463,13 +502,13 @@
         if (!more) break;
     }
 #undef DIL_LOAD
-    lsum += __shfl_xor(lsum, 32);
+    lsum += shflx(lsum, 32, lane);
     const float inv = 1.0f / lsum; float ss = 0.f;
 #pragma unroll
     for (int db = 0; db < 4; ++db)
 #pragma unroll
         for (int r = 0; r < 16; ++r) { const float v = o[db][r] * inv; o[db][r] = v; ss += v * v; }
-    ss += __shfl_xor(ss, 32);
+    ss += shflx(ss, 32, lane);
     const float rn = __builtin_amdgcn_rsqf(ss * (1.0f / 128.0f) + 1e-6f);
     bf16_t* op = MIX + (rowbase + tq) * DMODEL + h * 128;
 #pragma unroll
@@ -497,7 +536,7 @@
 constexpr int LDS_BYTES = 155648;
 constexpr int XCH_OFF = 131072;
 static_assert((size_t)11264 * LDK * 2 <= 47 * MiB && (size_t)6144 * LDK * 2 <= 26 * MiB && (size_t)2048 * LDK * 2 <= 9 * MiB && (size_t)8192 * LDK * 2 <= 34 * MiB && (size_t)8192 * LDQ * 2 <= 98 * MiB && att::INW == LDQ && att::DMODEL == LDK, "ws map");
-static_assert(att::DIL_WAVE * 8 <= LDS_BYTES - 64 && 3456 * 4 <= BAR_BYTES && 2 * att::DIFF_TILE <= LDS_BYTES && XCH_OFF + 8192 <= LDS_BYTES, "LDS map");
+static_assert(att::DIL_WAVE * 8 <= LDS_BYTES - 64 && 3456 * 4 <= BAR_BYTES && 2 * att::DIFF_TILE <= LDS_BYTES - 64 && XCH_OFF + 8192 <= LDS_BYTES, "LDS map");
 
 #define LAS __attribute__((address_space(3)))
 typedef unsigned short bf16;
@@ -506,25 +545,27 @@
 typedef float f32x4 __attribute__((ext_vector_type(4)));
 __device__ __forceinline__ unsigned f2bf(float f) { unsigned u = __builtin_bit_cast(unsigned, f); return (u + 0x7fffu + ((u >> 16) & 1u)) >> 16; }
 __device__ __forceinline__ unsigned pk2(float lo, float hi) { return f2bf(lo) | (f2bf(hi) << 16); }
-__device__ __forceinline__ float wave_sum(float v) {
-#pragma unroll
-    for (int o = 1; o < 64; o <<= 1) v += __shfl_xor(v, o);
+__device__ __forceinline__ float wave_sum(float v, int lane) {
+#pragma unroll
+    for (int o = 1; o < 64; o <<= 1) v += shflx(v, o, lane);
     return v;
 }
-__device__ __forceinline__ float wave_max(float v) {
-#pragma unroll
-    for (int o = 1; o < 64; o <<= 1) v = fmaxf(v, __shfl_xor(v, o));
+__device__ __forceinline__ float wave_max(float v, int lane) {
+#pragma unroll
+    for (int o = 1; o < 64; o <<= 1) v = fmaxf(v, shflx(v, o, lane));
     return v;
 }
-template <bool GLU> __device__ __forceinline__ void p0_transpose_item(const float* W, int K, int N, bf16* WT, int ldw, LAS float* scr, int item, int lane) {
+template <bool GLU> __device__ __forceinline__ void tr_load(const float* W, int N, int item, int lane, f32x4 (&v)[8]) {
+    const int nblk = N / 32, kb = item / nblk, nb = item % nblk, k0 = 64 * kb, n0 = 32 * nb;
+    const float* src = W + (size_t)(k0 + (lane >> 3)) * N + n0 + 4 * (lane & 7);
+#pragma unroll
+    for (int i = 0; i < 8; ++i) v[i] = __builtin_nontemporal_load((const f32x4*)(src + (size_t)(8 * i) * N));
+}
+template <bool GLU> __device__ __forceinline__ void tr_store(int K, int N, bf16* WT, int ldw, LAS float* scr, int item, int lane, const f32x4 (&v)[8]) {
     const int nblk = N / 32, kb = item / nblk, nb = item % nblk, k0 = 64 * kb, n0 = 32 * nb;
     int r0 = n0;
     if (GLU) { const int half = N / 2; r0 = n0 < half ? (n0 >> 7) * 256 + (n0 & 127) : ((n0 - half) >> 7) * 256 + 128 + ((n0 - half) & 127); }
     const int rg = lane >> 3, c4 = lane & 7;
-    f32x4 v[8];
-    const float* src = W + (size_t)(k0 + rg) * N + n0 + 4 * c4;
-#pragma unroll
-    for (int i = 0; i < 8; ++i) v[i] = __builtin_nontemporal_load((const f32x4*)(src + (size_t)(8 * i) * N));
 #pragma unroll
     for (int i = 0; i < 8; ++i) { LAS float* d = scr + (8 * i + rg) * 33 + 4 * c4; d[0] = v[i][0]; d[1] = v[i][1]; d[2] = v[i][2]; d[3] = v[i][3]; }
     asm volatile("s_waitcnt lgkmcnt(0)" ::: "memory");
@@ -534,6 +575,16 @@
         v4u o; o.x = pk2(s[0 * 33], s[1 * 33]); o.y = pk2(s[2 * 33], s[3 * 33]); o.z = pk2(s[4 * 33], s[5 * 33]); o.w = pk2(s[6 * 33], s[7 * 33]);
         *(v4u*)(WT + (size_t)(r0 + n) * ldw + k0 + 8 * c) = o; }
     asm volatile("s_waitcnt lgkmcnt(0)" ::: "memory");
+}
+template <bool GLU> __device__ __forceinline__ void tr_matrix(const float* W, int K, int N, bf16* WT, int ldw, LAS float* scr, int gw, int NGW, int lane) {
+    const int nitems = (K / 64) * (N / 32);
+    for (int it = gw; it < nitems; it += 2 * NGW) {
+        f32x4 va[8], vb[8]; const int it2 = it + NGW; const bool two = it2 < nitems;
+        tr_load<GLU>(W, N, it, lane, va);
+        if (two) tr_load<GLU>(W, N, it2, lane, vb);
+        tr_store<GLU>(K, N, WT, ldw, scr, it, lane, va);
+        if (two) tr_store<GLU>(K, N, WT, ldw, scr, it2, lane, vb);
+    }
 }
 
 #define XB_TMO      128
@@ -552,13 +603,14 @@
     if ((++_sp & 255u) == 0u) { if (xb_ld(&(bar)[XB_TMO])) break; if (_sp > XB_SPIN_CAP) { atomicAdd(&(bar)[XB_TMO], 1u); break; } } } } while (0)
 
 struct XcdBarrier {
-    unsigned* bar; unsigned x;
+    unsigned* bar; unsigned x; int wid;
     volatile LAS unsigned* st;
 };
 
-__device__ __forceinline__ XcdBarrier xcd_barrier_post(unsigned* bar, volatile LAS unsigned* st) {
-    XcdBarrier b; b.bar = bar; b.x = xb_xcc_id(); b.st = st;
-    if (threadIdx.x == 0) (void)xb_add(&bar[XB_XCNT(b.x)], 1u);
+__device__ __forceinline__ bool xb_lane0() { return lane_opaque() == 0; }
+__device__ __forceinline__ XcdBarrier xcd_barrier_post(unsigned* bar, volatile LAS unsigned* st, int wid) {
+    XcdBarrier b; b.bar = bar; b.x = xb_xcc_id(); b.st = st; b.wid = wid;
+    if (wid == 0 && xb_lane0()) (void)xb_add(&bar[XB_XCNT(b.x)], 1u);
     return b;
 }
 __device__ __forceinline__ void xcd_barrier_complete(unsigned* bar, unsigned x, unsigned& nloc, unsigned& nx) {
@@ -578,7 +630,7 @@
 __device__ __forceinline__ void xcd_barrier(const XcdBarrier& b) {
     asm volatile("s_waitcnt vmcnt(0)" ::: "memory");
     __syncthreads();
-    if (threadIdx.x == 0) {
+    if (b.wid == 0 && xb_lane0()) {
         unsigned* bar = b.bar;
         __builtin_amdgcn_s_waitcnt(0);
         unsigned nloc = b.st[0], nx = b.st[1];
@@ -613,13 +665,15 @@
     extern __shared__ __attribute__((aligned(16))) unsigned char lds_raw[];
     cg::grid_group grid = cg::this_grid();
     LAS unsigned char* lds = (LAS unsigned char*)lds_raw;
-    const int tid = threadIdx.x, lane = tid & 63, wid = __builtin_amdgcn_readfirstlane(tid >> 6);
+    const int wid = __builtin_amdgcn_readfirstlane((int)threadIdx.x >> 6);
+#define fresh_lane() lane_opaque()
+    const int lane = fresh_lane(), tid = wid * 64 + lane;
     const int G = gridDim.x, bx = blockIdx.x;
     unsigned char* ws = args.ws;
     volatile LAS unsigned* MISC = (volatile LAS unsigned*)(lds + LDS_BYTES - 64);
     if (tid < 16) MISC[tid] = 0u;
     __syncthreads();
-    const XcdBarrier bar = xcd_barrier_post((unsigned*)(ws + OFF_BAR), MISC + 8);
+    const XcdBarrier bar = xcd_barrier_post((unsigned*)(ws + OFF_BAR), MISC + 8, wid);
     if (G == 0x7fffffff) grid.sync();
     const float* x = args.in[0];
     float* out = args.out;
@@ -649,13 +703,13 @@
         LAS float* scr = (LAS float*)(lds + wid * 16384);
         const int gw = bx * NWAVES + wid, NGW = G * NWAVES;
         constexpr int I_FA = (DM / 64) * (2 * DFF / 32), I_FB = (DFF / 64) * (DM / 32), I_IN = (DM / 64) * (INW / 32), I_OUT = (DM / 64) * (DM / 32);
-        for (int it = gw; it < I_FA; it += NGW) p0_transpose_item<true>(args.in[2], DM, 2 * DFF, W1A, LDK, scr, it, lane);
+        tr_matrix<true>(args.in[2], DM, 2 * DFF, W1A, LDK, scr, gw, NGW, lane);
         const float* g1 = args.in[1];
         for (int m = gw; m < MROWS; m += NGW) {
             const f32x4* xr = (const f32x4*)(x + (size_t)m * DM) + lane; f32x4 v[8]; float s = 0.f;
 #pragma unroll
             for (int j = 0; j < 8; ++j) { v[j] = xr[64 * j]; s += (v[j][0] * v[j][0] + v[j][1] * v[j][1]) + (v[j][2] * v[j][2] + v[j][3] * v[j][3]); }
-            const float rstd = 1.0f / sqrtf(wave_sum(s) * (1.0f / DM) + 1e-6f);
+            const float rstd = 1.0f / sqrtf(wave_sum(s, lane) * (1.0f / DM) + 1e-6f);
             v2u* o8 = (v2u*)(XN + (size_t)m * LDK) + lane;
 #pragma unroll
             for (int j = 0; j < 8; ++j) { const f32x4 g = *((const f32x4*)g1 + lane + 64 * j); v2u w; w.x = pk2(v[j][0] * rstd * g[0], v[j][1] * rstd * g[1]); w.y = pk2(v[j][2] * rstd * g[2], v[j][3] * rstd * g[3]); o8[64 * j] = w; }
@@ -675,7 +729,7 @@
     { pg8::Gemm g{XN, W1A, MROWS, 2 * DFF, DM, LDK}; pg8::StaticOrder S; S.init(MROWS, 2 * DFF, G, bx);
       pg8::EpiSwiGLU E{ACT, DFF, nullptr};
       for (int rep = 0; rep < REP_G1; ++rep)
-      pg8::gemm_phase<pg8::EpiSwiGLU, pg8::StaticOrder, true, true>(lds, g, S, E); }
+      pg8::gemm_phase<pg8::EpiSwiGLU, pg8::StaticOrder, true, true>(lds, g, S, E, wid); }
     {
         constexpr int NU = (MROWS / 256) * (2 * DFF / 256);
         const int rounds = (NU + G - 1) / G; int first_idle = NU - (rounds - 1) * G, nidle = G - first_idle;
@@ -683,62 +737,70 @@
         if (bx >= first_idle) {
             LAS float* scr = (LAS float*)(lds + wid * 16384);
             const int gw = (bx - first_idle) * NWAVES + wid, NGW = nidle * NWAVES;
-            constexpr int I_FA = (DM / 64) * (2 * DFF / 32), I_FB = (DFF / 64) * (DM / 32), I_IN = (DM / 64) * (INW / 32), I_OUT = (DM / 64) * (DM / 32);
-            constexpr int NITEMS = I_FA + 2 * I_FB + I_IN + I_OUT;
-            for (int rep = 0; rep < REP_SHADOW; ++rep)
-            for (int it = gw; it < NITEMS; it += NGW) {
-                int r = it;
-                if (r < I_FB) { p0_transpose_item<false>(args.in[3], DFF, DM, W1B, DFF, scr, r, lane); continue; } r -= I_FB;
-                if (r < I_IN) { p0_transpose_item<false>(args.in[5], DM, INW, WIN, LDK, scr, r, lane); continue; } r -= I_IN;
-                if (r < I_OUT) { p0_transpose_item<false>(args.in[16], DM, DM, WOUT, LDK, scr, r, lane); continue; } r -= I_OUT;
-                if (r < I_FA) { p0_transpose_item<true>(args.in[18], DM, 2 * DFF, W2A, LDK, scr, r, lane); continue; } r -= I_FA;
-                p0_transpose_item<false>(args.in[19], DFF, DM, W2B, DFF, scr, r, lane);
+            for (int rep = 0; rep < REP_SHADOW; ++rep) {
+            tr_matrix<false>(args.in[3], DFF, DM, W1B, DFF, scr, gw, NGW, lane);
+            tr_matrix<false>(args.in[5], DM, INW, WIN, LDK, scr, gw, NGW, lane);
+            tr_matrix<false>(args.in[16], DM, DM, WOUT, LDK, scr, gw, NGW, lane);
+            tr_matrix<true>(args.in[18], DM, 2 * DFF, W2A, LDK, scr, gw, NGW, lane);
             }
         }
     }
     xcd_barrier(bar);
     { pg8::Gemm g{ACT, W1B, MROWS, DM, DFF, DFF}; pg8::StaticOrder S; S.init(MROWS, DM, G, bx);
-      if (REP_G2 > 1) { pg8::EpiResid<true> E2{x, out, 0.5f, XN, args.in[4], (float*)(ws + 900000)}; pg8::gemm_phase<pg8::EpiResid<true>, pg8::StaticOrder, true, true>(lds, g, S, E2); }
-      pg8::EpiResid<true> E{x, out, 0.5f, XN, args.in[4], rowss1};
-      pg8::gemm_phase<pg8::EpiResid<true>, pg8::StaticOrder, true, true>(lds, g, S, E); }
+      if (REP_G2 > 1) { pg8::EpiResid<true> E2{x, out, XN, args.in[4], (float*)(ws + 900000), 0.5f}; pg8::gemm_phase<pg8::EpiResid<true>, pg8::StaticOrder, true, true>(lds, g, S, E2, wid); }
+      pg8::EpiResid<true> E{x, out, XN, args.in[4], rowss1, 0.5f};
+      pg8::gemm_phase<pg8::EpiResid<true>, pg8::StaticOrder, true, true>(lds, g, S, E, wid); }
     xcd_barrier(bar);
     { pg8::Gemm g{XN, WIN, MROWS, INW, DM, LDK}; pg8::StaticOrder S; S.init(MROWS, INW, G, bx);
       pg8::EpiQKV E{QKV, rowss1, gtab, ropeA, ropeB, (LAS float*)(lds + XCH_OFF)};
       for (int rep = 0; rep < REP_G3; ++rep)
-      pg8::gemm_phase<pg8::EpiQKV, pg8::StaticOrder, true, true>(lds, g, S, E); }
+      pg8::gemm_phase<pg8::EpiQKV, pg8::StaticOrder, true, true>(lds, g, S, E, wid); }
     xcd_barrier(bar);
     {
         const float L2E = 1.4426950408889634f;
-        float gq = fmaxf(fabsf(args.in[6][lane]), fabsf(args.in[6][lane + 64])), gk = fmaxf(fabsf(args.in[7][lane]), fabsf(args.in[7][lane + 64]));
-        const float negMA = -1.02f * 11.313708498984761f * wave_max(gq) * wave_max(gk) * L2E;
-        const float negMB = -1.02f * 8.0f * wave_max(fabsf(args.in[8][lane])) * wave_max(fabsf(args.in[9][lane])) * L2E;
-        const float lam = __expf(wave_sum(args.in[10][lane] * args.in[11][lane])) - __expf(wave_sum(args.in[12][lane] * args.in[13][lane])) + 0.2f;
-        for (int rep = 0; rep < REP_DIFF; ++rep)
-        for (int u = bx; u < 512; u += G) {
-            const int bh = u >> 5, qblk = u & 31;
-            att::diff_unit((LAS char*)lds, QKV, MIX, bh >> 3, bh & 7, qblk, lam, negMB, args.in[15], tid, wid, lane);
-        }
-        for (int rep = 0; rep < REP_DIL; ++rep)
-        for (int wu = bx * NWAVES + wid; wu < 2048; wu += G * NWAVES) {
-            const int ib = wu & 7, r16 = (wu >> 3) & 15, h = (wu >> 7) & 7, b = wu >> 10;
-            att::dil_unit((LAS char*)lds + wid * att::DIL_WAVE, QKV, MIX, b, h, r16, ib, negMA, args.in[14], lane);
+        const int lane_a = fresh_lane();
+        const float gq = fmaxf(fabsf(args.in[6][lane_a]), fabsf(args.in[6][lane_a + 64])), gk = fmaxf(fabsf(args.in[7][lane_a]), fabsf(args.in[7][lane_a + 64]));
+        const float negMA = __builtin_bit_cast(float, __builtin_amdgcn_readfirstlane(__builtin_bit_cast(int, -1.02f * 11.313708498984761f * wave_max(gq, lane_a) * wave_max(gk, lane_a) * L2E)));
+        const float negMB = __builtin_bit_cast(float, __builtin_amdgcn_readfirstlane(__builtin_bit_cast(int, -1.02f * 8.0f * wave_max(fabsf(args.in[8][lane_a]), lane_a) * wave_max(fabsf(args.in[9][lane_a]), lane_a) * L2E)));
+        const float lam = __builtin_bit_cast(float, __builtin_amdgcn_readfirstlane(__builtin_bit_cast(int, __expf(wave_sum(args.in[10][lane_a] * args.in[11][lane_a], lane_a)) - __expf(wave_sum(args.in[12][lane_a] * args.in[13][lane_a], lane_a)) + 0.2f)));
+        {
+            const int tid_a = wid * 64 + fresh_lane();
+            for (int rep = 0; rep < REP_DIFF; ++rep)
+            for (int u = bx; u < 512; u += G) {
+                const int bh = u >> 5, qblk = u & 31;
+                att::diff_unit((LAS char*)lds, QKV, MIX, bh >> 3, bh & 7, qblk, lam, negMB, args.in[15], tid_a, wid, tid_a & 63);
+            }
+        }
+        {
+            const int lane_d = fresh_lane();
+            for (int rep = 0; rep < REP_DIL; ++rep)
+            for (int wu = bx * NWAVES + wid; wu < 2048; wu += G * NWAVES) {
+                const int ib = wu & 7, r16 = (wu >> 3) & 15, h = (wu >> 7) & 7, b = wu >> 10;
+                att::dil_unit((LAS char*)lds + wid * att::DIL_WAVE, QKV, MIX, b, h, r16, ib, negMA, args.in[14], lane_d);
+            }
         }
     }
     xcd_barrier(bar);
     { pg8::Gemm g{MIX, WOUT, MROWS, DM, DM, LDK}; pg8::StaticOrder S; S.init(MROWS, DM, G, bx);
-      if (REP_G5 > 1) { pg8::EpiResid<true> E2{out, (float*)(ws + WS_W1A), 1.0f, XN, args.in[17], (float*)(ws + 900000)}; pg8::gemm_phase<pg8::EpiResid<true>, pg8::StaticOrder, true, true>(lds, g, S, E2); }
-      pg8::EpiResid<true> E{out, out, 1.0f, XN, args.in[17], rowss2};
-      pg8::gemm_phase<pg8::EpiResid<true>, pg8::StaticOrder, true, true>(lds, g, S, E); }
+      if (REP_G5 > 1) { pg8::EpiResid<true> E2{out, (float*)(ws + WS_W1A), XN, args.in[17], (float*)(ws + 900000), 1.0f}; pg8::gemm_phase<pg8::EpiResid<true>, pg8::StaticOrder, true, true>(lds, g, S, E2, wid); }
+      pg8::EpiResid<true> E{out, out, XN, args.in[17], rowss2, 1.0f};
+      pg8::gemm_phase<pg8::EpiResid<true>, pg8::StaticOrder, true, true>(lds, g, S, E, wid); }
     xcd_barrier(bar);
     { pg8::Gemm g{XN, W2A, MROWS, 2 * DFF, DM, LDK}; pg8::StaticOrder S; S.init(MROWS, 2 * DFF, G, bx);
       pg8::EpiSwiGLU E{ACT, DFF, rowss2};
       for (int rep = 0; rep < REP_G6; ++rep)
-      pg8::gemm_phase<pg8::EpiSwiGLU, pg8::StaticOrder, true, true>(lds, g, S, E); }
+      pg8::gemm_phase<pg8::EpiSwiGLU, pg8::StaticOrder, true, true>(lds, g, S, E, wid); }
+    {
+        constexpr int NU = (MROWS / 256) * (2 * DFF / 256);
+        const int rounds = (NU + G - 1) / G; int first_idle = NU - (rounds - 1) * G, nidle = G - first_idle;
+        if (nidle <= 0) { first_idle = 0; nidle = G; }
+        if (bx >= first_idle) tr_matrix<false>(args.in[19], DFF, DM, W2B, DFF, (LAS float*)(lds + wid * 16384), (bx - first_idle) * NWAVES + wid, nidle * NWAVES, fresh_lane());
+    }
     xcd_barrier(bar);
     { pg8::Gemm g{ACT, W2B, MROWS, DM, DFF, DFF}; pg8::StaticOrder S; S.init(MROWS, DM, G, bx);
-      if (REP_G7 > 1) { pg8::EpiResid<false> E2{out, (float*)(ws + WS_W1A), 0.5f, nullptr, nullptr, nullptr}; pg8::gemm_phase<pg8::EpiResid<false>, pg8::StaticOrder, true, true>(lds, g, S, E2); }
-      pg8::EpiResid<false> E{out, out, 0.5f, nullptr, nullptr, nullptr};
-      pg8::gemm_phase<pg8::EpiResid<false>, pg8::StaticOrder, true, true>(lds, g, S, E); }
+      if (REP_G7 > 1) { pg8::EpiResid<false> E2{out, (float*)(ws + WS_W1A), nullptr, nullptr, nullptr, 0.5f}; pg8::gemm_phase<pg8::EpiResid<false>, pg8::StaticOrder, true, true>(lds, g, S, E2, wid); }
+      pg8::EpiResid<false> E{out, out, nullptr, nullptr, nullptr, 0.5f};
+      pg8::gemm_phase<pg8::EpiResid<false>, pg8::StaticOrder, true, true>(lds, g, S, E, wid); }
 }
 
 extern "C" void kernel_launch(void* const* d_in, const int* in_sizes, int n_in, void* d_out, int out_size, void* d_ws, size_t ws_size, hipStream_t stream) {
```
